# Kernel optimization log

Measured on AMD Instinct MI355X. Metric: run time of the kernel, lower is better.

The kernel has to match this reference:

```python
"""Hybrid interleaved diffusion / flow-matching trunk over latent tokens with an un-noised context prefix.

Layer i uses token mixer (i mod 3): 0 = bidirectional chunkwise mLSTM, 1 = windowed GQA with sink logits,
2 = differential attention. Every layer is followed by a squared-ReLU MLP. All sub-layers are adaLN-modulated
(latent tokens by SiLU(c), context tokens by SiLU(c_ctx), through the same per-layer linear map).

Inputs:  x (BATCH, SEQ, D_MODEL), c (BATCH, D_MODEL), ctx (BATCH, CTX_LEN, D_MODEL), c_ctx (D_MODEL,), weights.
Output:  latent stream (BATCH, SEQ, D_MODEL) after the final RMSNorm.
"""
import math
import jax
import jax.numpy as jnp
from jax import lax

D_MODEL = 1024
BATCH = 8
SEQ = 2048
DEPTH = 4

GRID_W = 64
CTX_LEN = 256
N_MIXERS = 3
D_FF = 4 * D_MODEL
NORM_EPS = 1e-6
ROPE_BASE = 10000.0

A_HEADS = 8
A_DQK = D_MODEL // (2 * A_HEADS)
A_DV = D_MODEL // A_HEADS
A_CHUNK = 128
A_IN = 2 * A_HEADS * A_DQK + A_HEADS * A_DV + D_MODEL + 4 * A_HEADS

SWA_HEADS = 16
SWA_KV_HEADS = 4
SWA_DH = D_MODEL // SWA_HEADS
SWA_GROUP = SWA_HEADS // SWA_KV_HEADS
WINDOW = 128
SWA_BLOCK = WINDOW
SWA_IN = (SWA_HEADS + 2 * SWA_KV_HEADS) * SWA_DH

DIFF_HEADS = 8
DIFF_DH = D_MODEL // (2 * DIFF_HEADS)
DIFF_DV = 2 * DIFF_DH
DIFF_BLOCK = 128
DIFF_IN = 4 * DIFF_HEADS * DIFF_DH + DIFF_HEADS * DIFF_DV

N_MLSTM = (DEPTH + N_MIXERS - 1) // N_MIXERS
N_SWA = (DEPTH + N_MIXERS - 2) // N_MIXERS
N_DIFF = (DEPTH + N_MIXERS - 3) // N_MIXERS


F32 = jnp.float32


def _rms_norm(x, g):
    xf = x.astype(F32)
    y = xf * lax.rsqrt(jnp.mean(xf * xf, axis=-1, keepdims=True) + NORM_EPS)
    return (y * g.astype(F32)).astype(x.dtype)


def _modulate(x, shift, scale):
    return x * (1.0 + scale) + shift


def _sq_relu_mlp(u, w1, w2):
    return jnp.square(jax.nn.relu(u @ w1)) @ w2


def _axial_rope_tables(n_tok, head_dim):
    """2-D axial rotary angles: first quarter of frequencies use the row, second quarter the column."""
    rows = n_tok // GRID_W
    row = jnp.repeat(jnp.arange(rows, dtype=jnp.int32), GRID_W).astype(F32)
    col = jnp.tile(jnp.arange(GRID_W, dtype=jnp.int32), rows).astype(F32)
    quarter = head_dim // 4
    inv = ROPE_BASE ** (-jnp.arange(quarter, dtype=F32) / quarter)
    ang = jnp.concatenate([row[:, None] * inv, col[:, None] * inv], axis=-1)
    return jnp.cos(ang), jnp.sin(ang)


def _apply_rope(x, cos, sin):
    """x: (B, T, H, dh); rotate pairs (j, j + dh/2)."""
    half = x.shape[-1] // 2
    x1, x2 = x[..., :half], x[..., half:]
    cs = cos[:, None, :].astype(x.dtype)
    sn = sin[:, None, :].astype(x.dtype)
    return jnp.concatenate([x1 * cs - x2 * sn, x1 * sn + x2 * cs], axis=-1)


def _to_chunks(t):
    """(B, T, H, ...) -> (B, H, n_chunks, A_CHUNK, ...)."""
    bsz, n, h = t.shape[:3]
    t = t.reshape((bsz, n // A_CHUNK, A_CHUNK, h) + t.shape[3:])
    return jnp.moveaxis(t, 3, 1)


def _from_chunks(t):
    """(B, H, n_chunks, A_CHUNK, ...) -> (B, T, H, ...)."""
    t = jnp.moveaxis(t, 1, 3)
    return t.reshape((t.shape[0], t.shape[1] * t.shape[2]) + t.shape[3:])


def _mlstm_direction(q, k, v, log_i, log_f, state, need_out):
    """One causal-in-scan-order mLSTM pass in chunkwise-parallel stabilised form.
    q,k: (B,T,H,A_DQK) f32; v: (B,T,H,A_DV) f32; log_i, log_f: (B,T,H) f32.
    state = (C (B,H,A_DQK,A_DV), n (B,H,A_DQK), m (B,H)), true values = stored * exp(m).
    Returns (h (B,T,H,A_DV) or None, final state)."""
    k_c, v_c = _to_chunks(k), _to_chunks(v)
    li, lf = _to_chunks(log_i), _to_chunks(log_f)
    b = jnp.cumsum(lf, axis=-1)
    b_last = b[..., -1]
    a = b_last[..., None] - b + li
    g = jnp.max(a, axis=-1)
    w = jnp.exp(a - g[..., None])
    kv = jnp.einsum("bhcs,bhcsd,bhcse->bhcde", w, k_c, v_c)
    kn = jnp.einsum("bhcs,bhcsd->bhcd", w, k_c)

    def step(carry, xs):
        c_st, n_st, m_st = carry
        bl, gj, kvj, knj = xs
        m_new = jnp.maximum(bl + m_st, gj)
        decay = jnp.exp(bl + m_st - m_new)
        inject = jnp.exp(gj - m_new)
        c_new = decay[..., None, None] * c_st + inject[..., None, None] * kvj
        n_new = decay[..., None] * n_st + inject[..., None] * knj
        return (c_new, n_new, m_new), (c_st, n_st, m_st)

    xs = (jnp.moveaxis(b_last, 2, 0), jnp.moveaxis(g, 2, 0), jnp.moveaxis(kv, 2, 0), jnp.moveaxis(kn, 2, 0))
    final, starts = lax.scan(step, state, xs)
    if not need_out:
        return None, final
    c0 = jnp.moveaxis(starts[0], 0, 2)
    n0 = jnp.moveaxis(starts[1], 0, 2)
    m0 = jnp.moveaxis(starts[2], 0, 2)
    q_c = _to_chunks(q)
    L = q_c.shape[-2]
    d = b[..., :, None] - b[..., None, :] + li[..., None, :]
    d = jnp.where(jnp.tril(jnp.ones((L, L), dtype=bool)), d, -jnp.inf)
    inter = b + m0[..., None]
    m_t = jnp.maximum(jnp.max(d, axis=-1), inter)
    wq = jnp.exp(d - m_t[..., None]) * jnp.einsum("bhctd,bhcsd->bhcts", q_c, k_c)
    carry_w = jnp.exp(inter - m_t)
    num = jnp.einsum("bhcts,bhcse->bhcte", wq, v_c) + carry_w[..., None] * jnp.einsum("bhctd,bhcde->bhcte", q_c, c0)
    den = jnp.sum(wq, axis=-1) + carry_w * jnp.einsum("bhctd,bhcd->bhct", q_c, n0)
    h = num / jnp.maximum(jnp.abs(den), jnp.exp(-m_t))[..., None]
    return _from_chunks(h), final


def _mlstm_mixer(u_ctx, u_lat, w_in, gate_b, head_norm, w_out, need_ctx):
    qk = A_HEADS * A_DQK
    vd = A_HEADS * A_DV
    splits = [qk, 2 * qk, 2 * qk + vd, 2 * qk + vd + D_MODEL]

    def project(u):
        bsz, n = u.shape[:2]
        q, k, v, o, gates = jnp.split(u @ w_in, splits, axis=-1)
        q = q.astype(F32).reshape(bsz, n, A_HEADS, A_DQK)
        k = k.astype(F32).reshape(bsz, n, A_HEADS, A_DQK) * (A_DQK ** -0.5)
        v = v.astype(F32).reshape(bsz, n, A_HEADS, A_DV)
        gates = gates.astype(F32).reshape(bsz, n, 4, A_HEADS) + gate_b.astype(F32)
        fwd = (gates[:, :, 0], jax.nn.log_sigmoid(gates[:, :, 1]))
        bwd = (gates[:, :, 2], jax.nn.log_sigmoid(gates[:, :, 3]))
        return q, k, v, o, fwd, bwd

    def flip(t):
        return jnp.flip(t, axis=1)

    cq, ck, cv, co, cf, cb = project(u_ctx)
    lq, lk, lv, lo, lf, lb = project(u_lat)
    bsz = u_lat.shape[0]
    zero = (jnp.zeros((bsz, A_HEADS, A_DQK, A_DV), F32), jnp.zeros((bsz, A_HEADS, A_DQK), F32),
            jnp.zeros((bsz, A_HEADS), F32))
    hcf, st_f = _mlstm_direction(cq, ck, cv, cf[0], cf[1], zero, need_ctx)
    hcb, st_b = _mlstm_direction(flip(cq), flip(ck), flip(cv), flip(cb[0]), flip(cb[1]), zero, need_ctx)
    hlf, _ = _mlstm_direction(lq, lk, lv, lf[0], lf[1], st_f, True)
    hlb, _ = _mlstm_direction(flip(lq), flip(lk), flip(lv), flip(lb[0]), flip(lb[1]), st_b, True)

    def finish(hf, hb, o):
        hs = hf + flip(hb)
        hn = hs * lax.rsqrt(jnp.mean(hs * hs, axis=-1, keepdims=True) + NORM_EPS)
        hn = hn * head_norm.astype(F32).reshape(A_HEADS, A_DV)
        bsz_, n = hs.shape[:2]
        return (hn.reshape(bsz_, n, vd).astype(o.dtype) * jax.nn.sigmoid(o)) @ w_out

    y_lat = finish(hlf, hlb, lo)
    y_ctx = finish(hcf, hcb, co) if need_ctx else None
    return y_lat, y_ctx


def _swa_mixer(u_ctx, u_lat, w_in, sink, w_out, cos, sin, need_ctx):
    scale = SWA_DH ** -0.5
    sink_g = sink.astype(F32).reshape(SWA_KV_HEADS, SWA_GROUP)[:, :, None]

    def project(u):
        bsz, n = u.shape[:2]
        q, k, v = jnp.split(u @ w_in, [SWA_HEADS * SWA_DH, (SWA_HEADS + SWA_KV_HEADS) * SWA_DH], axis=-1)
        return (q.reshape(bsz, n, SWA_HEADS, SWA_DH), k.reshape(bsz, n, SWA_KV_HEADS, SWA_DH),
                v.reshape(bsz, n, SWA_KV_HEADS, SWA_DH))

    cq, ck, cv = project(u_ctx)
    lq, lk, lv = project(u_lat)
    lq = _apply_rope(lq, cos, sin)
    lk = _apply_rope(lk, cos, sin)
    bsz, n_tok = u_lat.shape[:2]
    nb = n_tok // SWA_BLOCK
    kp = jnp.pad(lk, ((0, 0), (SWA_BLOCK, SWA_BLOCK), (0, 0), (0, 0)))
    vp = jnp.pad(lv, ((0, 0), (SWA_BLOCK, SWA_BLOCK), (0, 0), (0, 0)))
    q_blocks = jnp.moveaxis(lq.reshape(bsz, nb, SWA_BLOCK, SWA_KV_HEADS, SWA_GROUP, SWA_DH), 1, 0)
    q_idx = jnp.arange(SWA_BLOCK)[:, None]
    k_idx = jnp.arange(3 * SWA_BLOCK)[None, :]
    rel = k_idx - SWA_BLOCK - q_idx

    def block(args):
        j, qb = args
        kb = lax.dynamic_slice_in_dim(kp, j * SWA_BLOCK, 3 * SWA_BLOCK, axis=1)
        vb = lax.dynamic_slice_in_dim(vp, j * SWA_BLOCK, 3 * SWA_BLOCK, axis=1)
        kpos = j * SWA_BLOCK - SWA_BLOCK + k_idx
        valid = (jnp.abs(rel) <= WINDOW) & (kpos >= 0) & (kpos < n_tok)
        s_lat = jnp.einsum("bqhgd,bkhd->bhgqk", qb, kb).astype(F32) * scale
        s_lat = jnp.where(valid, s_lat, -jnp.inf)
        s_ctx = jnp.einsum("bqhgd,bchd->bhgqc", qb, ck).astype(F32) * scale
        m = jnp.maximum(jnp.maximum(jnp.max(s_lat, -1), jnp.max(s_ctx, -1)), sink_g)
        p_lat = jnp.exp(s_lat - m[..., None])
        p_ctx = jnp.exp(s_ctx - m[..., None])
        den = jnp.sum(p_lat, -1) + jnp.sum(p_ctx, -1) + jnp.exp(sink_g - m)
        o = jnp.einsum("bhgqk,bkhd->bqhgd", p_lat, vb) + jnp.einsum("bhgqc,bchd->bqhgd", p_ctx, cv)
        return o / jnp.moveaxis(den, 3, 1)[..., None]

    o_lat = lax.map(block, (jnp.arange(nb), q_blocks))
    o_lat = jnp.moveaxis(o_lat, 0, 1).reshape(bsz, n_tok, SWA_HEADS * SWA_DH)
    y_lat = o_lat.astype(u_lat.dtype) @ w_out
    if not need_ctx:
        return y_lat, None
    n_ctx = u_ctx.shape[1]
    cqg = cq.reshape(bsz, n_ctx, SWA_KV_HEADS, SWA_GROUP, SWA_DH)
    s = jnp.einsum("bqhgd,bchd->bhgqc", cqg, ck).astype(F32) * scale
    m = jnp.maximum(jnp.max(s, -1), sink_g)
    p = jnp.exp(s - m[..., None])
    den = jnp.sum(p, -1) + jnp.exp(sink_g - m)
    o_ctx = jnp.einsum("bhgqc,bchd->bqhgd", p, cv) / jnp.moveaxis(den, 3, 1)[..., None]
    y_ctx = o_ctx.reshape(bsz, n_ctx, SWA_HEADS * SWA_DH).astype(u_ctx.dtype) @ w_out
    return y_lat, y_ctx


def _diff_mixer(u_ctx, u_lat, w_in, lam_q1, lam_k1, lam_q2, lam_k2, head_norm, w_out, cos, sin,
                layer_idx, need_ctx):
    scale = DIFF_DH ** -0.5
    lam_init = 0.8 - 0.6 * math.exp(-0.3 * layer_idx)
    lam = (jnp.exp(jnp.sum(lam_q1.astype(F32) * lam_k1.astype(F32)))
           - jnp.exp(jnp.sum(lam_q2.astype(F32) * lam_k2.astype(F32))) + lam_init)
    qk = 2 * DIFF_HEADS * DIFF_DH

    def project(u, rope):
        bsz, n = u.shape[:2]
        q, k, v = jnp.split(u @ w_in, [qk, 2 * qk], axis=-1)
        q = q.reshape(bsz, n, 2 * DIFF_HEADS, DIFF_DH)
        k = k.reshape(bsz, n, 2 * DIFF_HEADS, DIFF_DH)
        if rope:
            q = _apply_rope(q, cos, sin)
            k = _apply_rope(k, cos, sin)
        return (q.reshape(bsz, n, DIFF_HEADS, 2, DIFF_DH), k.reshape(bsz, n, DIFF_HEADS, 2, DIFF_DH),
                v.reshape(bsz, n, DIFF_HEADS, DIFF_DV))

    def finish(o, dtype):
        od = o[:, :, :, 0] - lam * o[:, :, :, 1]
        od = od * lax.rsqrt(jnp.mean(od * od, axis=-1, keepdims=True) + NORM_EPS)
        od = od * head_norm.astype(F32).reshape(DIFF_HEADS, DIFF_DV) * (1.0 - lam_init)
        bsz, n = od.shape[:2]
        return od.reshape(bsz, n, DIFF_HEADS * DIFF_DV).astype(dtype) @ w_out

    cq, ck, cv = project(u_ctx, False)
    lq, lk, lv = project(u_lat, True)
    bsz, n_tok = u_lat.shape[:2]
    nb = n_tok // DIFF_BLOCK
    q_blocks = jnp.moveaxis(lq.reshape(bsz, nb, DIFF_BLOCK, DIFF_HEADS, 2, DIFF_DH), 1, 0)

    def block(qb):
        s_lat = jnp.einsum("bqhmd,bkhmd->bhmqk", qb, lk).astype(F32) * scale
        s_ctx = jnp.einsum("bqhmd,bchmd->bhmqc", qb, ck).astype(F32) * scale
        mx = jnp.maximum(jnp.max(s_lat, -1), jnp.max(s_ctx, -1))[..., None]
        p_lat = jnp.exp(s_lat - mx)
        p_ctx = jnp.exp(s_ctx - mx)
        den = jnp.sum(p_lat, -1) + jnp.sum(p_ctx, -1)
        o = jnp.einsum("bhmqk,bkhe->bqhme", p_lat, lv) + jnp.einsum("bhmqc,bche->bqhme", p_ctx, cv)
        return o / jnp.moveaxis(den, 3, 1)[..., None]

    o_lat = lax.map(block, q_blocks)
    o_lat = jnp.moveaxis(o_lat, 0, 1).reshape(bsz, n_tok, DIFF_HEADS, 2, DIFF_DV)
    y_lat = finish(o_lat, u_lat.dtype)
    if not need_ctx:
        return y_lat, None
    s = jnp.einsum("bqhmd,bkhmd->bhmqk", cq, ck).astype(F32) * scale
    a = jax.nn.softmax(s, axis=-1)
    o_ctx = jnp.einsum("bhmqk,bkhe->bqhme", a, cv)
    return y_lat, finish(o_ctx, u_ctx.dtype)


def setup_inputs(seed: int = 0) -> dict:
    key = jax.random.key(seed)
    ks = jax.random.split(key, 25)
    D = D_MODEL

    def nrm(k, shape, scale):
        return jax.random.normal(k, shape, F32) * scale

    forget_bias = jnp.linspace(3.0, 6.0, A_HEADS, dtype=F32)
    zeros_h = jnp.zeros((A_HEADS,), F32)
    gate_base = jnp.stack([zeros_h, forget_bias, zeros_h, forget_bias])
    return {
        "x": nrm(ks[0], (BATCH, SEQ, D), 1.0),
        "c": nrm(ks[1], (BATCH, D), 1.0),
        "ctx": nrm(ks[2], (BATCH, CTX_LEN, D), 1.0),
        "c_ctx": nrm(ks[3], (D,), 1.0),
        "ada_w": nrm(ks[4], (DEPTH, D, 6 * D), 0.5 * D ** -0.5),
        "ada_b": nrm(ks[5], (DEPTH, 6 * D), 0.02),
        "norm_mix": 1.0 + nrm(ks[6], (DEPTH, D), 0.02),
        "norm_ffn": 1.0 + nrm(ks[7], (DEPTH, D), 0.02),
        "ffn_w1": nrm(ks[8], (DEPTH, D, D_FF), D ** -0.5),
        "ffn_w2": nrm(ks[9], (DEPTH, D_FF, D), D_FF ** -0.5),
        "mlstm_w_in": nrm(ks[10], (N_MLSTM, D, A_IN), D ** -0.5),
        "mlstm_gate_b": gate_base + nrm(ks[11], (N_MLSTM, 4, A_HEADS), 0.1),
        "mlstm_head_norm": 1.0 + nrm(ks[12], (N_MLSTM, A_HEADS * A_DV), 0.02),
        "mlstm_w_out": nrm(ks[13], (N_MLSTM, A_HEADS * A_DV, D), (A_HEADS * A_DV) ** -0.5),
        "swa_w_in": nrm(ks[14], (N_SWA, D, SWA_IN), D ** -0.5),
        "swa_sink": nrm(ks[15], (N_SWA, SWA_HEADS), 0.5),
        "swa_w_out": nrm(ks[16], (N_SWA, SWA_HEADS * SWA_DH, D), (SWA_HEADS * SWA_DH) ** -0.5),
        "diff_w_in": nrm(ks[17], (N_DIFF, D, DIFF_IN), D ** -0.5),
        "diff_lambda_q1": nrm(ks[18], (N_DIFF, DIFF_DH), 0.1),
        "diff_lambda_k1": nrm(ks[19], (N_DIFF, DIFF_DH), 0.1),
        "diff_lambda_q2": nrm(ks[20], (N_DIFF, DIFF_DH), 0.1),
        "diff_lambda_k2": nrm(ks[21], (N_DIFF, DIFF_DH), 0.1),
        "diff_head_norm": 1.0 + nrm(ks[22], (N_DIFF, DIFF_HEADS * DIFF_DV), 0.02),
        "diff_w_out": nrm(ks[23], (N_DIFF, DIFF_HEADS * DIFF_DV, D), (DIFF_HEADS * DIFF_DV) ** -0.5),
        "final_norm": 1.0 + nrm(ks[24], (D,), 0.02),
    }


def reference(x, c, ctx, c_ctx, ada_w, ada_b, norm_mix, norm_ffn, ffn_w1, ffn_w2,
              mlstm_w_in, mlstm_gate_b, mlstm_head_norm, mlstm_w_out,
              swa_w_in, swa_sink, swa_w_out,
              diff_w_in, diff_lambda_q1, diff_lambda_k1, diff_lambda_q2, diff_lambda_k2,
              diff_head_norm, diff_w_out, final_norm):
    n_tok = x.shape[1]
    cos_s, sin_s = _axial_rope_tables(n_tok, SWA_DH)
    cos_d, sin_d = _axial_rope_tables(n_tok, DIFF_DH)
    cond_lat = jax.nn.silu(c)[:, None, :]
    cond_ctx = jax.nn.silu(c_ctx)[None, None, :]
    h, hc = x, ctx
    for i in range(DEPTH):
        kind, slot = i % N_MIXERS, i // N_MIXERS
        need_ctx = i < DEPTH - 1
        mod_l = jnp.split(cond_lat @ ada_w[i] + ada_b[i], 6, axis=-1)
        mod_c = jnp.split(cond_ctx @ ada_w[i] + ada_b[i], 6, axis=-1)
        u = _modulate(_rms_norm(h, norm_mix[i]), mod_l[0], mod_l[1])
        uc = _modulate(_rms_norm(hc, norm_mix[i]), mod_c[0], mod_c[1])
        if kind == 0:
            y, yc = _mlstm_mixer(uc, u, mlstm_w_in[slot], mlstm_gate_b[slot], mlstm_head_norm[slot],
                                 mlstm_w_out[slot], need_ctx)
        elif kind == 1:
            y, yc = _swa_mixer(uc, u, swa_w_in[slot], swa_sink[slot], swa_w_out[slot], cos_s, sin_s, need_ctx)
        else:
            y, yc = _diff_mixer(uc, u, diff_w_in[slot], diff_lambda_q1[slot], diff_lambda_k1[slot],
                                diff_lambda_q2[slot], diff_lambda_k2[slot], diff_head_norm[slot],
                                diff_w_out[slot], cos_d, sin_d, i, need_ctx)
        h = h + mod_l[2] * y
        h = h + mod_l[5] * _sq_relu_mlp(_modulate(_rms_norm(h, norm_ffn[i]), mod_l[3], mod_l[4]),
                                        ffn_w1[i], ffn_w2[i])
        if need_ctx:
            hc = hc + mod_c[2] * yc
            hc = hc + mod_c[5] * _sq_relu_mlp(_modulate(_rms_norm(hc, norm_ffn[i]), mod_c[3], mod_c[4]),
                                              ffn_w1[i], ffn_w2[i])
    return _rms_norm(h, final_norm)
```

## Files before the change

### kernel.hip

```cpp
#include <hip/hip_runtime.h>
#include <hip/hip_cooperative_groups.h>
#include <cstdio>
#include <cstdint>
namespace cg = cooperative_groups;
namespace pg8 {
#define PG8_LAS __attribute__((address_space(3)))
typedef unsigned short bf16_t;
typedef short bf16x8 __attribute__((ext_vector_type(8)));
typedef float f32x4 __attribute__((ext_vector_type(4)));
typedef unsigned u32x4 __attribute__((ext_vector_type(4)));
constexpr int BM = 256, BK = 64, HALF = 128, HTB = HALF * BK * 2  , STAGE_BYTES = 8 * HTB, NXCD = 8, WGM = 8;

__host__ __device__ __forceinline__ int lds_byte(int r, int c) { const int st = (r >> 4) * 2 + (c >> 5), rr = r & 15, cc = c & 31, ob = rr * 64 + cc * 2; return st * 1024 + (ob ^ (((ob >> 9) & 1) << 5)); }
__host__ __device__ __forceinline__ void stage_rc(int b, int& R, int& C) { const int st = b / 1024, sb = b % 1024, swz = sb ^ (((sb >> 9) & 1) << 5); R = (st >> 1) * 16 + swz / 64; C = (st & 1) * 32 + (swz % 64) / 2; }
__host__ __device__ __forceinline__ int perm32(int rho) { const int n = rho >> 4, i = rho & 15; return 8 * (i >> 2) + 4 * n + (i & 3); }

struct Unit { int pm, pn, pk; };
struct Gemm { const bf16_t* A; const bf16_t* Bt; int M, N, K, ldk; };

struct StaticOrder {
    int nM, nN, nwg, G, c;
    __host__ __device__ void init(int M, int N, int G_, int c_) { nM = M / BM; nN = N / BM; nwg = nM * nN; G = G_; c = c_; }
    __host__ __device__ bool next(int i, Unit& u) const {
        const long L = (long)i * G + c; if (L >= nwg) return false;
        int wgid = (int)L; { const int q = nwg / NXCD, r = nwg % NXCD, xcd = wgid % NXCD, off = wgid / NXCD; wgid = (xcd < r ? xcd * (q + 1) : r * (q + 1) + (xcd - r) * q) + off; }
        const int nig = WGM * nN, gid = wgid / nig, fm = gid * WGM, gsz = (nM - fm) < WGM ? (nM - fm) : WGM;
        u.pm = fm + ((wgid % nig) % gsz); u.pn = (wgid % nig) / gsz; u.pk = 0; return true;
    }
    __device__ __forceinline__ void a_ready(const Unit&) const {}
    __device__ __forceinline__ void done(const Unit&) const {}
};

struct SplitOrder {
    int nM, nN, nS, nwg, G, c;
    __host__ __device__ void init(int M, int N, int nS_, int G_, int c_) { nM = M / BM; nN = N / BM; nS = nS_; nwg = nM * nN * nS; G = G_; c = c_; }
    __host__ __device__ bool next(int i, Unit& u) const {
        const long L = (long)i * G + c; if (L >= nwg) return false;
        const int w = (int)L; u.pk = w % nS; const int t = w / nS; u.pn = t % nN; u.pm = t / nN; return true;
    }
    __device__ __forceinline__ void a_ready(const Unit&) const {}
    __device__ __forceinline__ void done(const Unit&) const {}
};

__device__ __forceinline__ unsigned cvt_pk_bf16(float lo, float hi) { unsigned r; asm volatile("v_cvt_pk_bf16_f32 %0, %1, %2" : "=v"(r) : "v"(lo), "v"(hi)); return r; }
template <class Epi, class Sched, bool ALIGN_EPI = false, bool SP2 = false>
__device__ __forceinline__ void gemm_phase(PG8_LAS unsigned char* lds, const Gemm g, const Sched& S, const Epi& E) {
    int tid_o = threadIdx.x; asm volatile("" : "+v"(tid_o)); const int tid = tid_o, wid = __builtin_amdgcn_readfirstlane(tid >> 6), lane = tid & 63, wr = wid >> 2, wc = wid & 3, fr = lane & 15, fq = lane >> 4;
    const int K = g.K, nt = K / BK, LDK = g.ldk;
    unsigned voffA[2], voffB[2];
#pragma unroll
    for (int i = 0; i < 2; ++i) { int R, C; stage_rc(tid * 16 + i * 8192, R, C); const int Rb = Epi::PERM ? ((R & ~31) + perm32(R & 31)) : R;
        voffA[i] = (unsigned)(R * LDK + C) * 2u; voffB[i] = (unsigned)(Rb * LDK + C) * 2u; }
    const size_t kstep = (size_t)(BK * 2);
    const size_t hstep = (size_t)HALF * LDK * 2;
    const size_t tstep = 2 * hstep;
    const unsigned ldsw = (unsigned)wid * 1024u;
    const int aoff = lds_byte(wr * 64 + fr, fq * 8), boff = lds_byte(wc * 32 + fr, fq * 8);
#define PG8_SA(b, h) (((b) * 2 + (h)) * HTB)
#define PG8_SB(b, h) ((4 + (b) * 2 + (h)) * HTB)
#define PG8_STAGE(bufoff, gbase, voff) do { _Pragma("unroll") for (int _i = 0; _i < 2; ++_i) \
        __builtin_amdgcn_global_load_lds((const unsigned*)((const char*)(gbase) + (voff)[_i]), (PG8_LAS unsigned*)(lds + (bufoff) + ldsw + _i * 8192), 16, 0, 0); } while (0)
#define PG8_LDA(dst, b, h) do { _Pragma("unroll") for (int m = 0; m < 4; ++m) _Pragma("unroll") for (int k = 0; k < 2; ++k) dst[m][k] = *(const PG8_LAS bf16x8*)(lds + PG8_SA(b, h) + aoff + m * 2048 + k * 1024); } while (0)
#define PG8_LDB(dst, b, h) do { _Pragma("unroll") for (int n = 0; n < 2; ++n) _Pragma("unroll") for (int k = 0; k < 2; ++k) dst[n][k] = *(const PG8_LAS bf16x8*)(lds + PG8_SB(b, h) + boff + n * 2048 + k * 1024); } while (0)
#define PG8_MMA(ai, bj, At, Bt) do { __builtin_amdgcn_s_setprio(1); _Pragma("unroll") for (int m = 0; m < 4; ++m) _Pragma("unroll") for (int n = 0; n < 2; ++n) _Pragma("unroll") for (int k = 0; k < 2; ++k) \
        acc[ai][bj][m][n] = __builtin_amdgcn_mfma_f32_16x16x32_bf16(Bt[n][k], At[m][k], acc[ai][bj][m][n], 0, 0, 0); __builtin_amdgcn_s_setprio(0); } while (0)
#define PG8_WAIT_V(n) asm volatile("s_waitcnt vmcnt(" #n ")" ::: "memory")
#define PG8_WAIT_L(n) asm volatile("s_waitcnt lgkmcnt(" #n ")" ::: "memory")
#define PG8_BAR __builtin_amdgcn_s_barrier()
#define PG8_SCHED __builtin_amdgcn_sched_barrier(0)
    Unit cur, nxt; int ui = 0;
    if (!S.next(0, cur)) return;
    f32x4 acc[2][2][4][2];
#pragma unroll
    for (int a = 0; a < 2; ++a)
#pragma unroll
        for (int b = 0; b < 2; ++b)
#pragma unroll
            for (int m = 0; m < 4; ++m)
#pragma unroll
                for (int n = 0; n < 2; ++n) acc[a][b][m][n] = (f32x4){0.f, 0.f, 0.f, 0.f};
    bf16x8 At[4][2], B0[2][2], B1[2][2];
    const char* cA = (const char*)g.A + (size_t)cur.pm * tstep + (size_t)cur.pk * K * 2; const char* cB = (const char*)g.Bt + (size_t)cur.pn * tstep + (size_t)cur.pk * K * 2;
    S.a_ready(cur);
    if constexpr (SP2) {
        PG8_STAGE(PG8_SB(0, 0), cB, voffB); PG8_STAGE(PG8_SB(0, 1), cB + hstep, voffB); PG8_STAGE(PG8_SA(0, 0), cA, voffA); PG8_STAGE(PG8_SA(0, 1), cA + hstep, voffA);
        if (wr == 1) PG8_BAR;
        PG8_WAIT_V(2); PG8_BAR;
        PG8_STAGE(PG8_SB(1, 0), cB + kstep, voffB); PG8_STAGE(PG8_SA(1, 0), cA + kstep, voffA); PG8_STAGE(PG8_SB(1, 1), cB + hstep + kstep, voffB);
        PG8_WAIT_V(6); PG8_BAR;
    } else {
        PG8_STAGE(PG8_SB(0, 0), cB, voffB); PG8_STAGE(PG8_SA(0, 0), cA, voffA); PG8_STAGE(PG8_SB(0, 1), cB + hstep, voffB); PG8_STAGE(PG8_SA(0, 1), cA + hstep, voffA);
        if (wr == 1) PG8_BAR;
        PG8_WAIT_V(4); PG8_BAR;
        PG8_STAGE(PG8_SB(1, 0), cB + kstep, voffB); PG8_STAGE(PG8_SA(1, 0), cA + kstep, voffA); PG8_STAGE(PG8_SB(1, 1), cB + hstep + kstep, voffB);
        PG8_WAIT_V(6); PG8_BAR;
    }
    for (;;) {
        const bool has_next = S.next(ui + 1, nxt);
        const char* nA = has_next ? (const char*)g.A + (size_t)nxt.pm * tstep + (size_t)nxt.pk * K * 2 : cA; const char* nB = has_next ? (const char*)g.Bt + (size_t)nxt.pn * tstep + (size_t)nxt.pk * K * 2 : cB;
        for (int t = 0; t < nt; t += 2) {
            const bool last = (t == nt - 2);
            const char* a1 = cA + (size_t)(t + 1) * kstep;
            const char* a2 = last ? nA : cA + (size_t)(t + 2) * kstep; const char* b2 = last ? nB : cB + (size_t)(t + 2) * kstep;
            const char* a3 = a2 + kstep; const char* b3 = b2 + kstep;
            if (last && has_next) S.a_ready(nxt);
            if constexpr (SP2) {
            PG8_LDB(B0, 0, 0); PG8_LDB(B1, 0, 1); PG8_SCHED; PG8_LDA(At, 0, 0); PG8_STAGE(PG8_SA(1, 1), a1 + hstep, voffA);
            PG8_WAIT_V(8); PG8_WAIT_L(0); PG8_BAR; PG8_MMA(0, 0, At, B0); PG8_MMA(0, 1, At, B1); PG8_BAR; PG8_SCHED;
            PG8_LDA(At, 0, 1); PG8_STAGE(PG8_SB(0, 0), b2, voffB); PG8_STAGE(PG8_SB(0, 1), b2 + hstep, voffB); PG8_STAGE(PG8_SA(0, 0), a2, voffA);
            PG8_WAIT_V(8); PG8_WAIT_L(0); PG8_BAR; PG8_MMA(1, 0, At, B0); PG8_MMA(1, 1, At, B1); PG8_BAR; PG8_SCHED;
            PG8_LDB(B0, 1, 0); PG8_LDB(B1, 1, 1); PG8_SCHED; PG8_LDA(At, 1, 0); PG8_STAGE(PG8_SA(0, 1), a2 + hstep, voffA);
            PG8_WAIT_V(8); PG8_WAIT_L(0); PG8_BAR; PG8_MMA(0, 0, At, B0); PG8_MMA(0, 1, At, B1); PG8_BAR; PG8_SCHED;
            PG8_LDA(At, 1, 1); PG8_STAGE(PG8_SB(1, 0), b3, voffB); PG8_STAGE(PG8_SB(1, 1), b3 + hstep, voffB); PG8_STAGE(PG8_SA(1, 0), a3, voffA);
            PG8_WAIT_V(8); PG8_WAIT_L(0); PG8_BAR; PG8_MMA(1, 0, At, B0); PG8_MMA(1, 1, At, B1); PG8_BAR; PG8_SCHED;
            } else {
            PG8_LDB(B0, 0, 0); PG8_SCHED; PG8_LDA(At, 0, 0); PG8_STAGE(PG8_SA(1, 1), a1 + hstep, voffA);
            PG8_WAIT_L(8); PG8_BAR; PG8_WAIT_L(0); PG8_MMA(0, 0, At, B0); PG8_BAR; PG8_SCHED;
            PG8_LDB(B1, 0, 1); PG8_STAGE(PG8_SB(0, 0), b2, voffB);
            PG8_BAR; PG8_WAIT_L(0); PG8_MMA(0, 1, At, B1); PG8_BAR;
            PG8_LDA(At, 0, 1); PG8_STAGE(PG8_SA(0, 0), a2, voffA);
            PG8_BAR; PG8_WAIT_L(0); PG8_MMA(1, 0, At, B0); PG8_BAR; PG8_SCHED;
            PG8_STAGE(PG8_SB(0, 1), b2 + hstep, voffB);
            PG8_WAIT_V(6); PG8_BAR; PG8_MMA(1, 1, At, B1); PG8_BAR;
            PG8_LDB(B0, 1, 0); PG8_SCHED; PG8_LDA(At, 1, 0); PG8_STAGE(PG8_SA(0, 1), a2 + hstep, voffA);
            PG8_WAIT_L(8); PG8_BAR; PG8_WAIT_L(0); PG8_MMA(0, 0, At, B0); PG8_BAR; PG8_SCHED;
            PG8_LDB(B1, 1, 1); PG8_STAGE(PG8_SB(1, 0), b3, voffB);
            PG8_BAR; PG8_WAIT_L(0); PG8_MMA(0, 1, At, B1); PG8_BAR;
            PG8_LDA(At, 1, 1); PG8_STAGE(PG8_SA(1, 0), a3, voffA);
            PG8_BAR; PG8_WAIT_L(0); PG8_MMA(1, 0, At, B0); PG8_BAR; PG8_SCHED;
            PG8_STAGE(PG8_SB(1, 1), b3 + hstep, voffB);
            PG8_WAIT_V(6); PG8_BAR; PG8_MMA(1, 1, At, B1); PG8_BAR;
            }
        }
        if constexpr (ALIGN_EPI) { if (wr == 0) PG8_BAR; }
        if constexpr (!Epi::AFTER_DRAIN) { E(acc, cur, wr, wc, fr, fq); S.done(cur); }
        if (!has_next) break;
#pragma unroll
        for (int a = 0; a < 2; ++a)
#pragma unroll
            for (int b = 0; b < 2; ++b)
#pragma unroll
                for (int m = 0; m < 4; ++m)
#pragma unroll
                    for (int n = 0; n < 2; ++n) acc[a][b][m][n] = (f32x4){0.f, 0.f, 0.f, 0.f};
        cur = nxt; cA = nA; cB = nB; ++ui;
        if constexpr (ALIGN_EPI) { if (wr == 1) PG8_BAR; }
    }
    PG8_WAIT_V(0);
    if constexpr (!ALIGN_EPI) { if (wr == 0) PG8_BAR; }
    PG8_BAR;
    if constexpr (Epi::AFTER_DRAIN) { E.fused(acc, cur, wr, wc, fr, fq, lds, wid, lane); S.done(cur); }
#undef PG8_SA
#undef PG8_SB
#undef PG8_STAGE
#undef PG8_LDA
#undef PG8_LDB
#undef PG8_MMA
#undef PG8_WAIT_V
#undef PG8_WAIT_L
#undef PG8_BAR
#undef PG8_SCHED
}
}
using pg8::bf16_t; using pg8::bf16x8; using pg8::f32x4; using pg8::u32x4;
#define LAS __attribute__((address_space(3)))
#define DI __device__ __forceinline__
typedef short s16x4 __attribute__((ext_vector_type(4)));
typedef short v4i16_t __attribute__((ext_vector_type(4)));
typedef float f32x16 __attribute__((ext_vector_type(16)));
typedef float f32x2_t __attribute__((ext_vector_type(2)));
typedef __bf16 bf16x2_t __attribute__((ext_vector_type(2)));
typedef unsigned u32x2 __attribute__((ext_vector_type(2)));
#define MFMA32(a, b, c) __builtin_amdgcn_mfma_f32_32x32x16_bf16((a), (b), (c), 0, 0, 0)

constexpr int DM = 1024, NB = 8, SEQ = 2048, CTX = 256, DEPTH = 4, DFF = 4096;
constexpr int MLAT = NB * SEQ, MCTX = NB * CTX, MTOT = MLAT + MCTX;
constexpr int NIN_A = 3328, NIN_B = 1536, NIN_C = 3072;
constexpr float EPS = 1e-6f;
constexpr size_t MiB = 1u << 20;
constexpr size_t WS_BARW = 1 * MiB + 768 * 1024;
constexpr size_t WS_MODS = 0, WS_ROPE = 1 * MiB, WS_HC = 2 * MiB, WS_WIN = 10 * MiB, WS_WOUT = 17 * MiB, WS_W1 = 19 * MiB, WS_W2 = 27 * MiB,
                 WS_ABUF = 36 * MiB, WS_BIG = 72 * MiB, WS_HF = 216 * MiB, WS_HB = 252 * MiB, WS_END = 288 * MiB;
constexpr int LDS_BYTES = 147456;
constexpr int NTHREADS = 512;

struct Params { const float* in[25]; float* out; unsigned char* ws; int ph_lo, ph_hi; };

DI unsigned pk2(float lo, float hi) { f32x2_t v = {lo, hi}; bf16x2_t b = __builtin_convertvector(v, bf16x2_t); return __builtin_bit_cast(unsigned, b); }
DI float bflo(unsigned u) { return __uint_as_float(u << 16); }
DI float bfhi(unsigned u) { return __uint_as_float(u & 0xffff0000u); }
DI float bf1(unsigned short u) { return __uint_as_float(((unsigned)u) << 16); }
DI float wave_sum(float v) {
#pragma unroll
    for (int o = 1; o < 64; o <<= 1) v += __shfl_xor(v, o);
    return v;
}
DI int crow(int i, int h) { return (i & 3) + 8 * (i >> 2) + 4 * h; }
DI s16x4 vtr(const LAS char* p) { return __builtin_bit_cast(s16x4, __builtin_amdgcn_ds_read_tr16_b64_v4i16((LAS v4i16_t*)p)); }
DI bf16x8 cat8(s16x4 lo, s16x4 hi) { return __builtin_shufflevector(lo, hi, 0, 1, 2, 3, 4, 5, 6, 7); }
template <int S> DI bf16x8 packP(const f32x16& x) {
    u32x4 p; p.x = pk2(x[8 * S + 0], x[8 * S + 1]); p.y = pk2(x[8 * S + 2], x[8 * S + 3]); p.z = pk2(x[8 * S + 4], x[8 * S + 5]); p.w = pk2(x[8 * S + 6], x[8 * S + 7]);
    return __builtin_bit_cast(bf16x8, p);
}
#define LDS_WAIT() asm volatile("s_waitcnt lgkmcnt(0)" ::: "memory")

struct EpiQKV {
    static constexpr bool PERM = true, AFTER_DRAIN = false;
    bf16_t* O; int ldc; int rope_cols; const float* rope;
    DI void operator()(const f32x4 (&acc)[2][2][4][2], const pg8::Unit& u, int wr, int wc, int fr, int fq) const {
        const int row0 = u.pm * 256 + wr * 64 + fr, col0 = u.pn * 256 + wc * 32 + 8 * fq;
        const bool do_rope = (u.pn * 256 < rope_cols) && (u.pm < 64);
#pragma unroll
        for (int ai = 0; ai < 2; ++ai)
#pragma unroll
            for (int m = 0; m < 4; ++m) {
                const int row = row0 + ai * 128 + m * 16; bf16_t* rowp = O + (size_t)row * ldc + col0; const int t = row & 2047;
#pragma unroll
                for (int bj = 0; bj < 2; ++bj) {
                    f32x4 v0 = acc[ai][bj][m][0], v1 = acc[ai][bj][m][1];
                    if (do_rope) {
                        const int j0 = ((col0 + bj * 128) & 63) >> 1;
                        const f32x4 cs0 = *(const f32x4*)(rope + (size_t)(t * 32 + j0) * 2), cs1 = *(const f32x4*)(rope + (size_t)(t * 32 + j0) * 2 + 4);
                        f32x4 r0, r1;
                        r0[0] = v0[0] * cs0[0] - v0[1] * cs0[1]; r0[1] = v0[0] * cs0[1] + v0[1] * cs0[0];
                        r0[2] = v0[2] * cs0[2] - v0[3] * cs0[3]; r0[3] = v0[2] * cs0[3] + v0[3] * cs0[2];
                        r1[0] = v1[0] * cs1[0] - v1[1] * cs1[1]; r1[1] = v1[0] * cs1[1] + v1[1] * cs1[0];
                        r1[2] = v1[2] * cs1[2] - v1[3] * cs1[3]; r1[3] = v1[2] * cs1[3] + v1[3] * cs1[2];
                        v0 = r0; v1 = r1;
                    }
                    u32x4 w; w.x = pk2(v0[0], v0[1]); w.y = pk2(v0[2], v0[3]); w.z = pk2(v1[0], v1[1]); w.w = pk2(v1[2], v1[3]);
                    *(u32x4*)(rowp + bj * 128) = w;
                }
            }
    }
};
struct EpiSqRelu {
    static constexpr bool PERM = true, AFTER_DRAIN = false;
    bf16_t* O; int ldc;
    DI void operator()(const f32x4 (&acc)[2][2][4][2], const pg8::Unit& u, int wr, int wc, int fr, int fq) const {
        const int row0 = u.pm * 256 + wr * 64 + fr, col0 = u.pn * 256 + wc * 32 + 8 * fq;
#pragma unroll
        for (int ai = 0; ai < 2; ++ai)
#pragma unroll
            for (int m = 0; m < 4; ++m) {
                bf16_t* rowp = O + (size_t)(row0 + ai * 128 + m * 16) * ldc + col0;
#pragma unroll
                for (int bj = 0; bj < 2; ++bj) {
                    f32x4 v0 = acc[ai][bj][m][0], v1 = acc[ai][bj][m][1];
#pragma unroll
                    for (int e = 0; e < 4; ++e) { float a = fmaxf(v0[e], 0.f), b = fmaxf(v1[e], 0.f); v0[e] = a * a; v1[e] = b * b; }
                    u32x4 w; w.x = pk2(v0[0], v0[1]); w.y = pk2(v0[2], v0[3]); w.z = pk2(v1[0], v1[1]); w.w = pk2(v1[2], v1[3]);
                    *(u32x4*)(rowp + bj * 128) = w;
                }
            }
    }
};
struct EpiResid {
    static constexpr bool PERM = true, AFTER_DRAIN = false;
    float* hlat; float* hctx; const float* gate_base; float gscale;
    DI void operator()(const f32x4 (&acc)[2][2][4][2], const pg8::Unit& u, int wr, int wc, int fr, int fq) const {
        const int idx = u.pm < 64 ? (u.pm >> 3) : 8;
        float* hb = u.pm < 64 ? hlat + (size_t)u.pm * 256 * DM : hctx + (size_t)(u.pm - 64) * 256 * DM;
        const int col0 = u.pn * 256 + wc * 32 + 8 * fq;
        const float* gp = gate_base + idx * 6144 + col0;
        float* rowp0 = hb + (size_t)(wr * 64 + fr) * DM + col0;
#pragma unroll
        for (int bj = 0; bj < 2; ++bj)
#pragma unroll
            for (int n = 0; n < 2; ++n) {
                const f32x4 g = *(const f32x4*)(gp + bj * 128 + 4 * n) * gscale;
#pragma unroll
                for (int ai = 0; ai < 2; ++ai)
#pragma unroll
                    for (int m = 0; m < 4; ++m) {
                        float* p = rowp0 + (size_t)(ai * 128 + m * 16) * DM + bj * 128 + 4 * n;
                        f32x4 h0 = *(f32x4*)p; h0 = h0 + g * acc[ai][bj][m][n]; *(f32x4*)p = h0;
                    }
            }
    }
};

struct EpiPartial {
    static constexpr bool PERM = true, AFTER_DRAIN = false;
    float* part; int rows;
    DI void operator()(const f32x4 (&acc)[2][2][4][2], const pg8::Unit& u, int wr, int wc, int fr, int fq) const {
        float* base = part + ((size_t)u.pk * rows + u.pm * 256 + wr * 64 + fr) * DM + u.pn * 256 + wc * 32 + 8 * fq;
#pragma unroll
        for (int ai = 0; ai < 2; ++ai)
#pragma unroll
            for (int m = 0; m < 4; ++m)
#pragma unroll
                for (int bj = 0; bj < 2; ++bj) { float* p = base + (size_t)(ai * 128 + m * 16) * DM + bj * 128; *(f32x4*)p = acc[ai][bj][m][0]; *(f32x4*)(p + 4) = acc[ai][bj][m][1]; }
    }
};

DI void norm_row(float* hrow, const float* g, const float* shift, const float* scale, bf16_t* orow, int lane, const float* part, int nsplit, size_t pstride, const float* pgate) {
    const f32x4* xr = (const f32x4*)hrow + lane;
    f32x4 v[4]; float s = 0.f;
#pragma unroll
    for (int j = 0; j < 4; ++j) v[j] = xr[64 * j];
    if (part) {
#pragma unroll
        for (int j = 0; j < 4; ++j) { f32x4 a = ((const f32x4*)part)[lane + 64 * j];
            for (int q = 1; q < nsplit; ++q) a = a + ((const f32x4*)(part + q * pstride))[lane + 64 * j];
            v[j] = v[j] + ((const f32x4*)pgate)[lane + 64 * j] * a; ((f32x4*)hrow)[lane + 64 * j] = v[j]; }
    }
#pragma unroll
    for (int j = 0; j < 4; ++j) s += (v[j][0] * v[j][0] + v[j][1] * v[j][1]) + (v[j][2] * v[j][2] + v[j][3] * v[j][3]);
    const float rstd = 1.f / sqrtf(wave_sum(s) * (1.f / DM) + EPS);
    u32x2* o8 = (u32x2*)orow + lane;
#pragma unroll
    for (int j = 0; j < 4; ++j) {
        const f32x4 gg = ((const f32x4*)g)[lane + 64 * j];
        f32x4 y = v[j] * rstd * gg;
        const f32x4 sh = ((const f32x4*)shift)[lane + 64 * j], sc = ((const f32x4*)scale)[lane + 64 * j]; y = y * (sc + 1.f) + sh;
        u32x2 w; w.x = pk2(y[0], y[1]); w.y = pk2(y[2], y[3]); o8[64 * j] = w;
    }
}
struct ConvDesc { const float* W; bf16_t* WT; int K, Nsrc, Ndst, rope_cols, sc_lo, sc_hi; };
DI void conv_item(const ConvDesc& d, LAS float* scr, int item, int lane) {
    const int nblk = d.Ndst / 32, kb = item / nblk, nb = item % nblk, k0 = 64 * kb, n0 = 32 * nb;
    const int q = lane & 31, nd = n0 + q;
    int ns = nd;
    if (nd < d.rope_cols) { const int head = nd >> 6, p = nd & 63; ns = head * 64 + (p >> 1) + 32 * (p & 1); }
    const bool valid = ns < d.Nsrc;
    const float scl = (nd >= d.sc_lo && nd < d.sc_hi) ? 0.125f : 1.f;
    const float* src = d.W + (size_t)k0 * d.Nsrc + (valid ? ns : 0);
#pragma unroll 8
    for (int i = 0; i < 32; ++i) { const int kk = 2 * i + (lane >> 5); const float w = src[(size_t)kk * d.Nsrc]; scr[kk * 33 + q] = valid ? w * scl : 0.f; }
    LDS_WAIT();
    const int c = lane & 7;
#pragma unroll
    for (int j = 0; j < 4; ++j) {
        const int n = (lane >> 3) + 8 * j; const LAS float* s = scr + (8 * c) * 33 + n;
        u32x4 o; o.x = pk2(s[0 * 33], s[1 * 33]); o.y = pk2(s[2 * 33], s[3 * 33]); o.z = pk2(s[4 * 33], s[5 * 33]); o.w = pk2(s[6 * 33], s[7 * 33]);
        *(u32x4*)(d.WT + (size_t)(n0 + n) * d.K + k0 + 8 * c) = o;
    }
    LDS_WAIT();
}
#define XB_TMO      128
#define XB_XCNT(j)  (256  + 64 * (j))
#define XB_XSUB(j)  (1280 + 64 * (j))
#define XB_XGEN(j)  (2304 + 64 * (j))
#define XB_TOP      3328
#define XB_TOPGEN   3392
#define XCD_BAR_WORDS 3456
#define XB_SPIN_CAP (1u << 18)

__device__ __forceinline__ unsigned xb_ld(unsigned* p)              { return __hip_atomic_load(p, __ATOMIC_RELAXED, __HIP_MEMORY_SCOPE_AGENT); }
__device__ __forceinline__ unsigned xb_add(unsigned* p, unsigned v) { return __hip_atomic_fetch_add(p, v, __ATOMIC_RELAXED, __HIP_MEMORY_SCOPE_AGENT); }
__device__ __forceinline__ unsigned xb_xcc_id() { return (unsigned)__builtin_amdgcn_s_getreg((3 << 11) | 20) & 0xFu; }
#define XB_SPIN(cond, bar) do { unsigned _sp = 0; while (cond) { __builtin_amdgcn_s_sleep(1); \
    if ((++_sp & 255u) == 0u) { if (xb_ld(&(bar)[XB_TMO])) break; if (_sp > XB_SPIN_CAP) { atomicAdd(&(bar)[XB_TMO], 1u); break; } } } } while (0)

struct XcdBarrier {
    unsigned* bar; unsigned x;
    volatile __attribute__((address_space(3))) unsigned* st;
};

__device__ __forceinline__ XcdBarrier xcd_barrier_post(unsigned* bar, volatile __attribute__((address_space(3))) unsigned* st) {
    XcdBarrier b; b.bar = bar; b.x = xb_xcc_id(); b.st = st;
    if (threadIdx.x == 0) (void)xb_add(&bar[XB_XCNT(b.x)], 1u);
    return b;
}
__device__ __forceinline__ void xcd_barrier_complete(unsigned* bar, unsigned x, unsigned& nloc, unsigned& nx) {
    const unsigned G = gridDim.x * gridDim.y * gridDim.z;
    unsigned sum, cnt, mine, sp = 0u;
    for (;;) {
        sum = 0u; cnt = 0u; mine = 0u;
#pragma unroll
        for (unsigned j = 0; j < 16; ++j) { const unsigned c = xb_ld(&bar[XB_XCNT(j)]); sum += c; cnt += (c > 0u) ? 1u : 0u; mine = (j == x) ? c : mine; }
        if (sum == G) break;
        __builtin_amdgcn_s_sleep(1);
        if ((++sp & 255u) == 0u) { if (xb_ld(&bar[XB_TMO])) break; if (sp > XB_SPIN_CAP) { atomicAdd(&bar[XB_TMO], 1u); break; } }
    }
    nloc = mine > 0u ? mine : 1u; nx = cnt > 0u ? cnt : 1u;
}

__device__ __forceinline__ void xcd_barrier(const XcdBarrier& b) {
    asm volatile("s_waitcnt vmcnt(0)" ::: "memory");
    __syncthreads();
    if (threadIdx.x == 0) {
        unsigned* bar = b.bar;
        __builtin_amdgcn_s_waitcnt(0);
        unsigned nloc = b.st[0], nx = b.st[1];
        if (nloc == 0u) { xcd_barrier_complete(bar, b.x, nloc, nx); b.st[0] = nloc; b.st[1] = nx; }
        const unsigned old = xb_add(&bar[XB_XSUB(b.x)], 1u);
        const unsigned gen = old / nloc;
        if (old + 1u == (gen + 1u) * nloc) {
            __builtin_amdgcn_fence(__ATOMIC_RELEASE, "agent");
            asm volatile("s_waitcnt vmcnt(0)" ::: "memory");
            const unsigned og = xb_add(&bar[XB_TOP], 1u);
            const unsigned tg = og / nx;
            if (og + 1u == (tg + 1u) * nx) xb_add(&bar[XB_TOPGEN], 1u);
            else XB_SPIN(xb_ld(&bar[XB_TOPGEN]) == tg, bar);
            __builtin_amdgcn_fence(__ATOMIC_ACQUIRE, "agent");
            xb_add(&bar[XB_XGEN(b.x)], 1u);
            asm volatile("s_waitcnt vmcnt(0)" ::: "memory");
        } else {
            XB_SPIN(xb_ld(&bar[XB_XGEN(b.x)]) == gen, bar);
            __builtin_amdgcn_fence(__ATOMIC_ACQUIRE, "agent");
            asm volatile("s_waitcnt vmcnt(0)" ::: "memory");
        }
    }
    __syncthreads();
}
DI void swa_phase(LAS char* lds, const bf16_t* QKV, bf16_t* Obuf, const float* sink, bool need_ctx) {
    int tid_ = threadIdx.x; asm volatile("" : "+v"(tid_)); const int tid = tid_, lane = tid & 63, w = __builtin_amdgcn_readfirstlane(tid >> 6), r = lane & 31, h = lane >> 5;
    const int g = w >> 1, th = w & 1;
    const int i16 = lane & 15, q4 = i16 >> 2, p4 = i16 & 3, g1 = (lane >> 4) & 1;
    LAS char* Kimg = lds; LAS char* Vimg = lds + 9216;
    const int srow = tid >> 3, piece = tid & 7;
    const int nunits = 1024 + (need_ctx ? 128 : 0);
    for (int u = blockIdx.x; u < nunits; u += gridDim.x) {
        int b, kvh, qrow0, t0 = 0, c_lo = 0, n_lat = 0;
        if (u < 1024) { b = u >> 7; kvh = (u >> 5) & 3; t0 = (u & 31) * 64; qrow0 = b * SEQ + t0;
            c_lo = t0 == 0 ? 2 : (t0 == 64 ? 1 : 0); int c_hi = (2176 - t0) / 64; if (c_hi > 5) c_hi = 5; n_lat = c_hi - c_lo; }
        else { const int v = u - 1024; b = v >> 4; kvh = (v >> 2) & 3; qrow0 = MLAT + b * CTX + (v & 3) * 64; }
        const int n = n_lat + 4;
        const int qrow = qrow0 + 32 * th + r, hq = kvh * 4 + g;
        bf16x8 qf[4];
#pragma unroll
        for (int s = 0; s < 4; ++s) qf[s] = *(const bf16x8*)(QKV + (size_t)qrow * NIN_B + hq * 64 + 16 * s + 8 * h);
        float m = sink[hq], l = (h == 0) ? 1.f : 0.f;
        f32x16 O[2];
#pragma unroll
        for (int i = 0; i < 16; ++i) { O[0][i] = 0.f; O[1][i] = 0.f; }
        u32x4 kreg, vreg;
        { const int base = (0 < n_lat) ? b * SEQ + t0 - 128 + 64 * c_lo : MLAT + b * CTX;
          const bf16_t* gp = QKV + (size_t)(base + srow) * NIN_B + kvh * 64 + piece * 8; kreg = *(const u32x4*)(gp + 1024); vreg = *(const u32x4*)(gp + 1280); }
        for (int i = 0; i < n; ++i) {
            __syncthreads();
            *(LAS u32x4*)(Kimg + srow * 144 + piece * 16) = kreg; *(LAS u32x4*)(Vimg + srow * 144 + piece * 16) = vreg;
            __syncthreads();
            if (i + 1 < n) { const int ii = i + 1; const int base = (ii < n_lat) ? b * SEQ + t0 - 128 + 64 * (c_lo + ii) : MLAT + b * CTX + 64 * (ii - n_lat);
                const bf16_t* gp = QKV + (size_t)(base + srow) * NIN_B + kvh * 64 + piece * 8; kreg = *(const u32x4*)(gp + 1024); vreg = *(const u32x4*)(gp + 1280); }
            const bool masked = i < n_lat; const int kpos0 = t0 - 128 + 64 * (c_lo + i), qp = t0 + 32 * th + r;
#pragma unroll
            for (int tile = 0; tile < 2; ++tile) {
                f32x16 S;
#pragma unroll
                for (int e = 0; e < 16; ++e) S[e] = 0.f;
#pragma unroll
                for (int s = 0; s < 4; ++s) { const bf16x8 kf = *(const LAS bf16x8*)(Kimg + (32 * tile + r) * 144 + (16 * s + 8 * h) * 2); S = MFMA32(kf, qf[s], S); }
                if (masked) {
#pragma unroll
                    for (int e = 0; e < 16; ++e) { const int d = kpos0 + 32 * tile + crow(e, h) - qp; if (d > 128 || d < -128) S[e] = -INFINITY; }
                }
                float tmax = S[0];
#pragma unroll
                for (int e = 1; e < 16; ++e) tmax = fmaxf(tmax, S[e]);
                tmax = fmaxf(tmax, __shfl_xor(tmax, 32));
                const float mn = fmaxf(m, tmax), alpha = __expf(m - mn); m = mn;
                float ls = 0.f;
#pragma unroll
                for (int e = 0; e < 16; ++e) { S[e] = __expf(S[e] - mn); ls += S[e]; }
                l = l * alpha + ls;
#pragma unroll
                for (int e = 0; e < 16; ++e) { O[0][e] *= alpha; O[1][e] *= alpha; }
                const bf16x8 pf0 = packP<0>(S), pf1 = packP<1>(S);
#pragma unroll
                for (int blk = 0; blk < 2; ++blk) {
                    const LAS char* vp = Vimg + (32 * tile + 4 * h + q4) * 144 + 2 * (32 * blk + 16 * g1) + 8 * p4;
                    const bf16x8 vf0 = cat8(vtr(vp), vtr(vp + 8 * 144)), vf1 = cat8(vtr(vp + 16 * 144), vtr(vp + 24 * 144));
                    O[blk] = MFMA32(vf0, pf0, O[blk]); O[blk] = MFMA32(vf1, pf1, O[blk]);
                }
            }
        }
        const float inv = 1.f / (l + __shfl_xor(l, 32));
        bf16_t* orow = Obuf + (size_t)qrow * DM + hq * 64 + 4 * h;
#pragma unroll
        for (int blk = 0; blk < 2; ++blk)
#pragma unroll
            for (int ig = 0; ig < 4; ++ig) { u32x2 o; o.x = pk2(O[blk][4 * ig] * inv, O[blk][4 * ig + 1] * inv); o.y = pk2(O[blk][4 * ig + 2] * inv, O[blk][4 * ig + 3] * inv);
                *(u32x2*)(orow + 32 * blk + 8 * ig) = o; }
    }
    __syncthreads();
}

DI void diff_phase(LAS char* lds, const bf16_t* QKV, bf16_t* Obuf, const float* hnorm, float lam, float one_m_lam_init, bool need_ctx) {
    int tid_ = threadIdx.x; asm volatile("" : "+v"(tid_)); const int tid = tid_, lane = tid & 63, w = __builtin_amdgcn_readfirstlane(tid >> 6), r = lane & 31, h = lane >> 5;
    const int mp = w >> 2, tb = w & 3;
    const int i16 = lane & 15, q4 = i16 >> 2, p4 = i16 & 3, g1 = (lane >> 4) & 1;
    LAS char* Kimg = lds; LAS char* Vimg = lds + 17408;
    LAS float* X = (LAS float*)(lds + 34816);
    const int srow = tid >> 3, piece = tid & 7;
    const int nunits = 1024 + (need_ctx ? 128 : 0);
    for (int u = blockIdx.x; u < nunits; u += gridDim.x) {
        int b, hh, qrow0, n_lat;
        if (u < 1024) { b = u >> 7; hh = (u >> 4) & 7; qrow0 = b * SEQ + (u & 15) * 128; n_lat = 32; }
        else { const int v = u - 1024; b = v >> 4; hh = (v >> 1) & 7; qrow0 = MLAT + b * CTX + (v & 1) * 128; n_lat = 0; }
        const int n = n_lat + 4;
        const int qrow = qrow0 + 32 * tb + r;
        bf16x8 qf[4];
#pragma unroll
        for (int s = 0; s < 4; ++s) qf[s] = *(const bf16x8*)(QKV + (size_t)qrow * NIN_C + (hh * 2 + mp) * 64 + 16 * s + 8 * h);
        float m = -INFINITY, l = 0.f;
        f32x16 O[4];
#pragma unroll
        for (int bk = 0; bk < 4; ++bk)
#pragma unroll
            for (int i = 0; i < 16; ++i) O[bk][i] = 0.f;
        u32x4 kreg[2], vreg[2];
        { const int base = (0 < n_lat) ? b * SEQ : MLAT + b * CTX;
          const bf16_t* gp = QKV + (size_t)(base + srow) * NIN_C + hh * 128 + piece * 8;
          kreg[0] = *(const u32x4*)(gp + 1024); kreg[1] = *(const u32x4*)(gp + 1024 + 64); vreg[0] = *(const u32x4*)(gp + 2048); vreg[1] = *(const u32x4*)(gp + 2048 + 64); }
        for (int i = 0; i < n; ++i) {
            __syncthreads();
            *(LAS u32x4*)(Kimg + srow * 272 + piece * 16) = kreg[0]; *(LAS u32x4*)(Kimg + srow * 272 + 128 + piece * 16) = kreg[1];
            *(LAS u32x4*)(Vimg + srow * 272 + piece * 16) = vreg[0]; *(LAS u32x4*)(Vimg + srow * 272 + 128 + piece * 16) = vreg[1];
            __syncthreads();
            if (i + 1 < n) { const int ii = i + 1; const int base = (ii < n_lat) ? b * SEQ + 64 * ii : MLAT + b * CTX + 64 * (ii - n_lat);
                const bf16_t* gp = QKV + (size_t)(base + srow) * NIN_C + hh * 128 + piece * 8;
                kreg[0] = *(const u32x4*)(gp + 1024); kreg[1] = *(const u32x4*)(gp + 1024 + 64); vreg[0] = *(const u32x4*)(gp + 2048); vreg[1] = *(const u32x4*)(gp + 2048 + 64); }
#pragma unroll
            for (int tile = 0; tile < 2; ++tile) {
                f32x16 S;
#pragma unroll
                for (int e = 0; e < 16; ++e) S[e] = 0.f;
#pragma unroll
                for (int s = 0; s < 4; ++s) { const bf16x8 kf = *(const LAS bf16x8*)(Kimg + (32 * tile + r) * 272 + mp * 128 + (16 * s + 8 * h) * 2); S = MFMA32(kf, qf[s], S); }
                float tmax = S[0];
#pragma unroll
                for (int e = 1; e < 16; ++e) tmax = fmaxf(tmax, S[e]);
                tmax = fmaxf(tmax, __shfl_xor(tmax, 32));
                const float mn = fmaxf(m, tmax), alpha = __expf(m - mn); m = mn;
                float ls = 0.f;
#pragma unroll
                for (int e = 0; e < 16; ++e) { S[e] = __expf(S[e] - mn); ls += S[e]; }
                l = l * alpha + ls;
#pragma unroll
                for (int bk = 0; bk < 4; ++bk)
#pragma unroll
                    for (int e = 0; e < 16; ++e) O[bk][e] *= alpha;
                const bf16x8 pf0 = packP<0>(S), pf1 = packP<1>(S);
#pragma unroll
                for (int blk = 0; blk < 4; ++blk) {
                    const LAS char* vp = Vimg + (32 * tile + 4 * h + q4) * 272 + 2 * (32 * blk + 16 * g1) + 8 * p4;
                    const bf16x8 vf0 = cat8(vtr(vp), vtr(vp + 8 * 272)), vf1 = cat8(vtr(vp + 16 * 272), vtr(vp + 24 * 272));
                    O[blk] = MFMA32(vf0, pf0, O[blk]); O[blk] = MFMA32(vf1, pf1, O[blk]);
                }
            }
        }
        const float inv = 1.f / (l + __shfl_xor(l, 32));
        if (mp == 1) {
#pragma unroll
            for (int blk = 0; blk < 4; ++blk)
#pragma unroll
                for (int e = 0; e < 16; ++e) X[(tb * 128 + 32 * blk + crow(e, h)) * 32 + r] = O[blk][e] * inv;
        }
        __syncthreads();
        if (mp == 0) {
            float ss = 0.f;
#pragma unroll
            for (int blk = 0; blk < 4; ++blk)
#pragma unroll
                for (int e = 0; e < 16; ++e) { const float od = O[blk][e] * inv - lam * X[(tb * 128 + 32 * blk + crow(e, h)) * 32 + r]; O[blk][e] = od; ss += od * od; }
            ss += __shfl_xor(ss, 32);
            const float rstd = one_m_lam_init / sqrtf(ss * (1.f / 128.f) + EPS);
            bf16_t* orow = Obuf + (size_t)qrow * DM + hh * 128 + 4 * h; const float* hn = hnorm + hh * 128 + 4 * h;
#pragma unroll
            for (int blk = 0; blk < 4; ++blk)
#pragma unroll
                for (int ig = 0; ig < 4; ++ig) { const f32x4 gn = *(const f32x4*)(hn + 32 * blk + 8 * ig);
                    u32x2 o; o.x = pk2(O[blk][4 * ig] * rstd * gn[0], O[blk][4 * ig + 1] * rstd * gn[1]); o.y = pk2(O[blk][4 * ig + 2] * rstd * gn[2], O[blk][4 * ig + 3] * rstd * gn[3]);
                    *(u32x2*)(orow + 32 * blk + 8 * ig) = o; }
        }
    }
    __syncthreads();
}
DI void mlstm_scan(LAS char* lds, const bf16_t* QKV, const float* gate_b, bf16_t* HF, bf16_t* HB, bool need_ctx) {
    int tid_ = threadIdx.x; asm volatile("" : "+v"(tid_)); const int tid = tid_, lane = tid & 63, w = __builtin_amdgcn_readfirstlane(tid >> 6), r = lane & 31, h = lane >> 5;
    const int tb = w & 3, dvh = w >> 2, dvb = w & 3, db = w >> 2;
    const int i16 = lane & 15, q4 = i16 >> 2, p4 = i16 & 3, g1 = (lane >> 4) & 1;
    LAS char* Qimg = lds;
    LAS char* Kimg = lds + 18432;
    LAS char* Vimg = lds + 36864;
    LAS char* Cimg = lds + 71680;
    LAS float* bvec = (LAS float*)(lds + 89088);
    LAS float* evec = bvec + 128;
    LAS float* cvec = bvec + 256;
    LAS float* n0 = bvec + 384;
    LAS float* npart = bvec + 448;
    LAS float* scal = bvec + 960;
    for (int it = blockIdx.x; it < 128; it += gridDim.x) {
        const int b = it >> 4, hh = (it >> 1) & 7, dir = it & 1;
        const float gb_i = gate_b[(2 * dir) * 8 + hh], gb_f = gate_b[(2 * dir + 1) * 8 + hh];
        bf16_t* HO = dir ? HB : HF;
        f32x16 Cacc;
#pragma unroll
        for (int e = 0; e < 16; ++e) Cacc[e] = 0.f;
        const int srow = tid >> 2, pc = tid & 3;
        u32x4 qreg[2], kreg[2], vreg[4]; float raw_i = 0.f, raw_f = 0.f;
#define ML_BASE(ci) ((ci) < 2 ? MLAT + b * CTX + 128 * (dir ? 1 - (ci) : (ci)) : b * SEQ + 128 * (dir ? 15 - ((ci) - 2) : ((ci) - 2)))
#define ML_LOAD(ci) do { const int base_ = ML_BASE(ci); const int grow_ = dir ? base_ + 127 - srow : base_ + srow; \
            const bf16_t* gp_ = QKV + (size_t)grow_ * NIN_A + hh * 64 + pc * 8; \
            qreg[0] = *(const u32x4*)(gp_); qreg[1] = *(const u32x4*)(gp_ + 32); kreg[0] = *(const u32x4*)(gp_ + 512); kreg[1] = *(const u32x4*)(gp_ + 512 + 32); \
            const bf16_t* gv_ = QKV + (size_t)grow_ * NIN_A + 1024 + hh * 128 + pc * 8; \
            vreg[0] = *(const u32x4*)(gv_); vreg[1] = *(const u32x4*)(gv_ + 32); vreg[2] = *(const u32x4*)(gv_ + 64); vreg[3] = *(const u32x4*)(gv_ + 96); \
            if (tid < 128) { const int gr2_ = dir ? base_ + 127 - tid : base_ + tid; const bf16_t* gg_ = QKV + (size_t)gr2_ * NIN_A + 3072 + (2 * dir) * 8 + hh; raw_i = bf1(gg_[0]); raw_f = bf1(gg_[8]); } } while (0)
        ML_LOAD(0);
        __syncthreads();
        for (int ci = 0; ci < 18; ++ci) {
            *(LAS u32x4*)(Qimg + srow * 144 + pc * 16) = qreg[0]; *(LAS u32x4*)(Qimg + srow * 144 + 64 + pc * 16) = qreg[1];
            *(LAS u32x4*)(Kimg + srow * 144 + pc * 16) = kreg[0]; *(LAS u32x4*)(Kimg + srow * 144 + 64 + pc * 16) = kreg[1];
#pragma unroll
            for (int k = 0; k < 4; ++k) *(LAS u32x4*)(Vimg + srow * 272 + 64 * k + pc * 16) = vreg[k];
            if (tid < 128) { const float xf = raw_f + gb_f; evec[tid] = raw_i + gb_i; bvec[tid] = fminf(xf, 0.f) - log1pf(__expf(-fabsf(xf))); }
#pragma unroll
            for (int ig = 0; ig < 4; ++ig) { u32x2 o; o.x = pk2(Cacc[4 * ig], Cacc[4 * ig + 1]); o.y = pk2(Cacc[4 * ig + 2], Cacc[4 * ig + 3]);
                *(LAS u32x2*)(Cimg + (32 * db + r) * 272 + 2 * (32 * dvb + 8 * ig + 4 * h)) = o; }
            if (tid < 64) { float nn = 0.f; if (ci > 0) { const float dec = __expf(scal[0] - scal[1]); nn = dec * n0[tid];
#pragma unroll
                    for (int p = 0; p < 8; ++p) nn += npart[p * 64 + tid]; }
                n0[tid] = nn; }
            __syncthreads();
            if (w == 0) {
                const float m0 = (ci > 0) ? scal[2] + scal[1] : 0.f;
                const float lf0 = bvec[2 * lane], lf1 = bvec[2 * lane + 1], li0 = evec[2 * lane], li1 = evec[2 * lane + 1];
                const float s2 = lf0 + lf1; float inc = s2;
#pragma unroll
                for (int o = 1; o < 64; o <<= 1) { const float v = __shfl_up(inc, o); if (lane >= o) inc += v; }
                const float b0 = inc - s2 + lf0, b1 = inc;
                const float e0 = li0 - b0, e1 = li1 - b1;
                float mx = fmaxf(e0, e1);
#pragma unroll
                for (int o = 1; o < 64; o <<= 1) { const float v = __shfl_up(mx, o); if (lane >= o) mx = fmaxf(mx, v); }
                float ex = __shfl_up(mx, 1); if (lane == 0) ex = -INFINITY;
                const float M0 = fmaxf(ex, e0), M1 = mx;
                LDS_WAIT();
                bvec[2 * lane] = b0; bvec[2 * lane + 1] = b1; evec[2 * lane] = e0; evec[2 * lane + 1] = e1;
                cvec[2 * lane] = fmaxf(M0, m0); cvec[2 * lane + 1] = fmaxf(M1, m0);
                if (lane == 63) { scal[0] = m0; scal[1] = fmaxf(M1, m0); scal[2] = b1; }
            }
            __syncthreads();
            if (ci + 1 < 18) ML_LOAD(ci + 1);
            const float m0 = scal[0], c127 = scal[1];
            {
                const int t = 32 * tb + r;
                const float c_t = cvec[t], b_t = bvec[t], cw = __expf(m0 - c_t);
                bf16x8 qf[4];
#pragma unroll
                for (int ks = 0; ks < 4; ++ks) qf[ks] = *(const LAS bf16x8*)(Qimg + t * 144 + (16 * ks + 8 * h) * 2);
                f32x16 acc[2];
#pragma unroll
                for (int e = 0; e < 16; ++e) { acc[0][e] = 0.f; acc[1][e] = 0.f; }
                float dn = 0.f;
#pragma unroll
                for (int ks = 0; ks < 4; ++ks) {
#pragma unroll
                    for (int blk = 0; blk < 2; ++blk) {
                        const LAS char* cp = Cimg + (16 * ks + 8 * h + q4) * 272 + 2 * (64 * dvh + 32 * blk + 16 * g1) + 8 * p4;
                        const bf16x8 cf = cat8(vtr(cp), vtr(cp + 4 * 272));
                        acc[blk] = MFMA32(cf, qf[ks], acc[blk]);
                    }
                    const u32x4 qu = __builtin_bit_cast(u32x4, qf[ks]); const LAS float* np = n0 + 16 * ks + 8 * h;
                    dn += bflo(qu.x) * np[0] + bfhi(qu.x) * np[1] + bflo(qu.y) * np[2] + bfhi(qu.y) * np[3] + bflo(qu.z) * np[4] + bfhi(qu.z) * np[5] + bflo(qu.w) * np[6] + bfhi(qu.w) * np[7];
                }
                dn += __shfl_xor(dn, 32);
#pragma unroll
                for (int e = 0; e < 16; ++e) { acc[0][e] *= cw; acc[1][e] *= cw; }
                float dsum = 0.f;
                for (int st = 0; st <= tb; ++st) {
                    f32x16 S;
#pragma unroll
                    for (int e = 0; e < 16; ++e) S[e] = 0.f;
#pragma unroll
                    for (int ks = 0; ks < 4; ++ks) { const bf16x8 kf = *(const LAS bf16x8*)(Kimg + (32 * st + r) * 144 + (16 * ks + 8 * h) * 2); S = MFMA32(kf, qf[ks], S); }
#pragma unroll
                    for (int e = 0; e < 16; ++e) { const int s = 32 * st + crow(e, h); const float wgt = (s <= t) ? __expf(evec[s] - c_t) : 0.f; S[e] *= wgt; dsum += S[e]; }
                    const bf16x8 pf0 = packP<0>(S), pf1 = packP<1>(S);
#pragma unroll
                    for (int blk = 0; blk < 2; ++blk) {
                        const LAS char* vp = Vimg + (32 * st + 4 * h + q4) * 272 + 2 * (64 * dvh + 32 * blk + 16 * g1) + 8 * p4;
                        const bf16x8 vf0 = cat8(vtr(vp), vtr(vp + 8 * 272)), vf1 = cat8(vtr(vp + 16 * 272), vtr(vp + 24 * 272));
                        acc[blk] = MFMA32(vf0, pf0, acc[blk]); acc[blk] = MFMA32(vf1, pf1, acc[blk]);
                    }
                }
                dsum += __shfl_xor(dsum, 32);
                const float den = dsum + cw * dn;
                const float inv = 1.f / fmaxf(fabsf(den), __expf(-(b_t + c_t)));
                if (ci >= 2 || need_ctx) {
                    const int base = ML_BASE(ci); const int orow_i = dir ? base + 127 - t : base + t;
                    bf16_t* orow = HO + (size_t)orow_i * DM + hh * 128 + 64 * dvh + 4 * h;
#pragma unroll
                    for (int blk = 0; blk < 2; ++blk)
#pragma unroll
                        for (int ig = 0; ig < 4; ++ig) { u32x2 o; o.x = pk2(acc[blk][4 * ig] * inv, acc[blk][4 * ig + 1] * inv); o.y = pk2(acc[blk][4 * ig + 2] * inv, acc[blk][4 * ig + 3] * inv);
                            *(u32x2*)(orow + 32 * blk + 8 * ig) = o; }
                }
            }
            {
                const float dec = __expf(m0 - c127);
#pragma unroll
                for (int e = 0; e < 16; ++e) Cacc[e] *= dec;
#pragma unroll
                for (int ks = 0; ks < 8; ++ks) {
                    const LAS char* vp = Vimg + (16 * ks + 8 * h + q4) * 272 + 2 * (32 * dvb + 16 * g1) + 8 * p4;
                    const bf16x8 vf = cat8(vtr(vp), vtr(vp + 4 * 272));
                    const LAS char* kp = Kimg + (16 * ks + 8 * h + q4) * 144 + 2 * (32 * db + 16 * g1) + 8 * p4;
                    const s16x4 klo = vtr(kp), khi = vtr(kp + 4 * 144);
                    const LAS float* ep = evec + 16 * ks + 8 * h;
                    float kw[8];
#pragma unroll
                    for (int j = 0; j < 4; ++j) { kw[j] = bf1((unsigned short)klo[j]) * __expf(ep[j] - c127); kw[4 + j] = bf1((unsigned short)khi[j]) * __expf(ep[4 + j] - c127); }
                    u32x4 kk; kk.x = pk2(kw[0], kw[1]); kk.y = pk2(kw[2], kw[3]); kk.z = pk2(kw[4], kw[5]); kk.w = pk2(kw[6], kw[7]);
                    Cacc = MFMA32(vf, __builtin_bit_cast(bf16x8, kk), Cacc);
                }
                const int d = tid & 63; float np_ = 0.f;
#pragma unroll
                for (int s = 0; s < 16; ++s) { const int ss = 16 * w + s; np_ += __expf(evec[ss] - c127) * bf1(*(const LAS unsigned short*)(Kimg + ss * 144 + 2 * d)); }
                npart[w * 64 + d] = np_;
            }
            __syncthreads();
        }
#undef ML_LOAD
#undef ML_BASE
    }
    __syncthreads();
}

DI void mlstm_finish_row(const bf16_t* HF, const bf16_t* HB, const bf16_t* QKV, const float* hnorm, bf16_t* Obuf, int row, int lane) {
    const int c0 = 16 * lane;
    const u32x4 f0 = *(const u32x4*)(HF + (size_t)row * DM + c0), f1 = *(const u32x4*)(HF + (size_t)row * DM + c0 + 8);
    const u32x4 b0 = *(const u32x4*)(HB + (size_t)row * DM + c0), b1 = *(const u32x4*)(HB + (size_t)row * DM + c0 + 8);
    const u32x4 o0 = *(const u32x4*)(QKV + (size_t)row * NIN_A + 2048 + c0), o1 = *(const u32x4*)(QKV + (size_t)row * NIN_A + 2048 + c0 + 8);
    float hs[16], og[16];
#pragma unroll
    for (int k = 0; k < 4; ++k) { hs[2 * k] = bflo(f0[k]) + bflo(b0[k]); hs[2 * k + 1] = bfhi(f0[k]) + bfhi(b0[k]); hs[8 + 2 * k] = bflo(f1[k]) + bflo(b1[k]); hs[8 + 2 * k + 1] = bfhi(f1[k]) + bfhi(b1[k]);
        og[2 * k] = bflo(o0[k]); og[2 * k + 1] = bfhi(o0[k]); og[8 + 2 * k] = bflo(o1[k]); og[8 + 2 * k + 1] = bfhi(o1[k]); }
    float ss = 0.f;
#pragma unroll
    for (int k = 0; k < 16; ++k) ss += hs[k] * hs[k];
    ss += __shfl_xor(ss, 1); ss += __shfl_xor(ss, 2); ss += __shfl_xor(ss, 4);
    const float rstd = 1.f / sqrtf(ss * (1.f / 128.f) + EPS);
    float y[16];
#pragma unroll
    for (int k = 0; k < 16; ++k) y[k] = hs[k] * rstd * hnorm[c0 + k] * (1.f / (1.f + __expf(-og[k])));
    u32x4 w0, w1; w0.x = pk2(y[0], y[1]); w0.y = pk2(y[2], y[3]); w0.z = pk2(y[4], y[5]); w0.w = pk2(y[6], y[7]);
    w1.x = pk2(y[8], y[9]); w1.y = pk2(y[10], y[11]); w1.z = pk2(y[12], y[13]); w1.w = pk2(y[14], y[15]);
    *(u32x4*)(Obuf + (size_t)row * DM + c0) = w0; *(u32x4*)(Obuf + (size_t)row * DM + c0 + 8) = w1;
}
DI void p0_phase(const Params& P, LAS char* lds) {
    int tid_ = threadIdx.x; asm volatile("" : "+v"(tid_)); const int tid = tid_;
    float* mods = (float*)(P.ws + WS_MODS); float* rope = (float*)(P.ws + WS_ROPE); float* hc = (float*)(P.ws + WS_HC);
    const float* c = P.in[1]; const float* cctx = P.in[3]; const float* ada_w = P.in[4]; const float* ada_b = P.in[5];
    { const size_t gt = (size_t)blockIdx.x * NTHREADS + tid, gs = (size_t)gridDim.x * NTHREADS;
      const f32x4* xs = (const f32x4*)P.in[0]; f32x4* xd = (f32x4*)P.out;
      for (size_t i = gt; i < (size_t)MLAT * DM / 4; i += gs) xd[i] = xs[i];
      const f32x4* cs = (const f32x4*)P.in[2]; f32x4* cd = (f32x4*)hc;
      for (size_t i = gt; i < (size_t)MCTX * DM / 4; i += gs) cd[i] = cs[i];
      for (size_t i = gt; i < (size_t)SEQ * 32; i += gs) { const int t = (int)(i >> 5), j = (int)(i & 31);
          const float pos = (float)((j < 16) ? (t >> 6) : (t & 63)); const float inv = powf(10000.0f, -(float)(j & 15) / 16.0f); const float ang = pos * inv;
          rope[2 * i] = cosf(ang); rope[2 * i + 1] = sinf(ang); } }
    LAS float* sc = (LAS float*)lds;
    LAS float* part = sc + 9 * 1024;
    for (int i = tid; i < 9 * 1024; i += NTHREADS) { const int idx = i >> 10, k = i & 1023; const float v = idx < 8 ? c[idx * 1024 + k] : cctx[k]; sc[i] = v / (1.f + expf(-v)); }
    __syncthreads();
    for (int item = blockIdx.x; item < 4 * 48; item += gridDim.x) {
        const int l = item / 48, cb = item % 48, col = tid & 127, kq = tid >> 7;
        const float* W = ada_w + (size_t)l * 1024 * 6144 + cb * 128 + col;
        float acc[9];
#pragma unroll
        for (int i = 0; i < 9; ++i) acc[i] = 0.f;
#pragma unroll 8
        for (int k = kq * 256; k < kq * 256 + 256; ++k) { const float wv = W[(size_t)k * 6144];
#pragma unroll
            for (int i = 0; i < 9; ++i) acc[i] += sc[i * 1024 + k] * wv; }
#pragma unroll
        for (int i = 0; i < 9; ++i) part[(kq * 9 + i) * 128 + col] = acc[i];
        __syncthreads();
        for (int o = tid; o < 9 * 128; o += NTHREADS) { const int i = o >> 7, cc = o & 127;
            const float s = (part[(0 * 9 + i) * 128 + cc] + part[(1 * 9 + i) * 128 + cc]) + (part[(2 * 9 + i) * 128 + cc] + part[(3 * 9 + i) * 128 + cc]) + ada_b[l * 6144 + cb * 128 + cc];
            mods[(size_t)(l * 9 + i) * 6144 + cb * 128 + cc] = s; }
        __syncthreads();
    }
}

__global__ void __launch_bounds__(NTHREADS, 2) mega(Params P) {
    extern __shared__ __attribute__((aligned(16))) unsigned char lds_raw[];
    LAS char* lds = (LAS char*)lds_raw;
    cg::grid_group grid = cg::this_grid();
#define THIN_IDS int tid_ = threadIdx.x; asm volatile("" : "+v"(tid_)); const int lane = tid_ & 63, wave = __builtin_amdgcn_readfirstlane(tid_ >> 6); const int gw = blockIdx.x * 8 + wave, NGW = gridDim.x * 8;
    const int lo = P.ph_lo, hi = P.ph_hi;
    int ph = 0;
#define RUN(k) ((k) >= lo && (k) < hi)
#define SEAM(k) do { if ((k) >= lo && (k) + 1 < hi) { if ((k) == 0) { grid.sync(); bar = xcd_barrier_post((unsigned*)(ws + WS_BARW), (volatile LAS unsigned*)(lds + LDS_BYTES - 64)); } else xcd_barrier(bar); } } while (0)
    unsigned char* ws = P.ws;
    float* mods = (float*)(ws + WS_MODS); const float* rope = (const float*)(ws + WS_ROPE); float* hc = (float*)(ws + WS_HC);
    bf16_t* Win = (bf16_t*)(ws + WS_WIN); bf16_t* Wout = (bf16_t*)(ws + WS_WOUT); bf16_t* W1 = (bf16_t*)(ws + WS_W1); bf16_t* W2 = (bf16_t*)(ws + WS_W2);
    bf16_t* Abuf = (bf16_t*)(ws + WS_ABUF); bf16_t* BIG = (bf16_t*)(ws + WS_BIG); bf16_t* HF = (bf16_t*)(ws + WS_HF); bf16_t* HB = (bf16_t*)(ws + WS_HB);
    float* hlat = P.out; float* PART = (float*)(ws + WS_HF);
    XcdBarrier bar; bar.bar = (unsigned*)(ws + WS_BARW); bar.x = 0; bar.st = (volatile LAS unsigned*)(lds + LDS_BYTES - 64);
    if (threadIdx.x < 16) ((volatile LAS unsigned*)(lds + LDS_BYTES - 64))[threadIdx.x] = 0u;
    if (blockIdx.x == 0 && lo == 0) for (int i = threadIdx.x; i < XCD_BAR_WORDS; i += NTHREADS) ((unsigned*)(ws + WS_BARW))[i] = 0u;
    __syncthreads();

    #ifndef REP_P0
#define REP_P0 1
#endif
#ifndef REP_G24
#define REP_G24 1
#endif
#ifndef REP_N1
#define REP_N1 1
#endif
#ifndef REP_N2
#define REP_N2 1
#endif
#ifndef REP_G1
#define REP_G1 1
#endif
#ifndef REP_G3
#define REP_G3 1
#endif
    if (RUN(ph)) for (int rep = 0; rep < REP_P0; ++rep) { p0_phase(P, lds); __syncthreads(); }
    SEAM(ph); ++ph;
#ifdef EXTRA_SYNCS
    if (hi - lo > 1) for (int q = 0; q < EXTRA_SYNCS; ++q) xcd_barrier(bar);
#endif

#pragma unroll 1
    for (int l = 0; l < DEPTH; ++l) {
        const int kind = l % 3, slot = l / 3;
        const bool need_ctx = l < DEPTH - 1;
        const int Mrows = need_ctx ? MTOT : MLAT;
        const int Nin = kind == 0 ? NIN_A : (kind == 1 ? NIN_B : NIN_C);
        const float* modl = mods + (size_t)l * 9 * 6144;
        if (RUN(ph)) for (int rep = 0; rep < REP_N1; ++rep) {
            THIN_IDS
            LAS float* scr = (LAS float*)(lds + wave * 16384);
            ConvDesc cin, cout, c1, c2;
            if (kind == 0) cin = ConvDesc{P.in[10] + (size_t)slot * 1024 * 3104, Win, 1024, 3104, NIN_A, 0, 512, 1024};
            else if (kind == 1) cin = ConvDesc{P.in[14], Win, 1024, 1536, NIN_B, 1280, 0, 1024};
            else cin = ConvDesc{P.in[17], Win, 1024, 3072, NIN_C, 2048, 0, 1024};
            const float* wo = kind == 0 ? P.in[13] + (size_t)slot * 1024 * 1024 : (kind == 1 ? P.in[16] : P.in[23]);
            cout = ConvDesc{wo, Wout, 1024, 1024, 1024, 0, 0, 0};
            c1 = ConvDesc{P.in[8] + (size_t)l * 1024 * 4096, W1, 1024, 4096, 4096, 0, 0, 0};
            c2 = ConvDesc{P.in[9] + (size_t)l * 4096 * 1024, W2, 4096, 1024, 1024, 0, 0, 0};
            const int n_in = 16 * (Nin / 32), n_out = 16 * 32, n_1 = 16 * 128, n_2 = 64 * 32;
            for (int it = gw; it < n_in + n_out + n_1 + n_2; it += NGW) {
                int rr = it;
                if (rr < n_in) { conv_item(cin, scr, rr, lane); continue; } rr -= n_in;
                if (rr < n_out) { conv_item(cout, scr, rr, lane); continue; } rr -= n_out;
                if (rr < n_1) { conv_item(c1, scr, rr, lane); continue; } rr -= n_1;
                conv_item(c2, scr, rr, lane);
            }
            const float* gn = P.in[6] + l * DM;
            for (int row = gw; row < MTOT; row += NGW) {
                const int idx = row < MLAT ? (row >> 11) : 8;
                float* hrow = row < MLAT ? hlat + (size_t)row * DM : hc + (size_t)(row - MLAT) * DM;
                const bool fold = (row >= MLAT) && (l > 0);
                norm_row(hrow, gn, modl + idx * 6144 + 0 * 1024, modl + idx * 6144 + 1 * 1024, Abuf + (size_t)row * DM, lane,
                         fold ? PART + (size_t)(row - MLAT) * DM : nullptr, 8, (size_t)MCTX * DM, modl - 9 * 6144 + 8 * 6144 + 5 * 1024);
            }
        }
        SEAM(ph); ++ph;
        if (RUN(ph)) for (int rep = 0; rep < REP_G1; ++rep) {
            pg8::Gemm g{Abuf, Win, MTOT, Nin, DM, DM}; pg8::StaticOrder S; S.init(MTOT, Nin, gridDim.x, blockIdx.x);
            EpiQKV E{BIG, Nin, kind == 0 ? 0 : (kind == 1 ? 1280 : 2048), rope};
#ifndef DIS_G1
            pg8::gemm_phase<EpiQKV, pg8::StaticOrder, true, true>((LAS unsigned char*)lds, g, S, E);
#endif
        }
        SEAM(ph); ++ph;
        if (RUN(ph)) {
            if (kind == 0) {
#ifndef DIS_ML
                mlstm_scan(lds, BIG, P.in[11] + slot * 32, HF, HB, need_ctx);
#ifdef DBL_ML
                mlstm_scan(lds, BIG, P.in[11] + slot * 32, HF, HB, need_ctx);
#endif
#endif
            } else if (kind == 1) {
#ifndef DIS_SWA
                swa_phase(lds, BIG, Abuf, P.in[15], need_ctx);
#ifdef DBL_SWA
                swa_phase(lds, BIG, Abuf, P.in[15], need_ctx);
#endif
#endif
            }
            else {
                float s1 = 0.f, s2 = 0.f;
                for (int i = 0; i < 64; ++i) { s1 += P.in[18][i] * P.in[19][i]; s2 += P.in[20][i] * P.in[21][i]; }
                const float lam_init = 0.47071301834358416f;
                const float lam = expf(s1) - expf(s2) + lam_init;
#ifndef DIS_DIFF
                diff_phase(lds, BIG, Abuf, P.in[22], lam, 1.f - lam_init, need_ctx);
#ifdef DBL_DIFF
                diff_phase(lds, BIG, Abuf, P.in[22], lam, 1.f - lam_init, need_ctx);
#endif
#endif
            }
        }
        SEAM(ph); ++ph;
        if (kind == 0) {
            if (RUN(ph)) {
                THIN_IDS
                const float* hn = P.in[12] + slot * 1024;
                for (int row = gw; row < Mrows; row += NGW) mlstm_finish_row(HF, HB, BIG, hn, Abuf, row, lane);
            }
            SEAM(ph);
        }
        ++ph;
        if (RUN(ph)) for (int rep = 0; rep < REP_G24; ++rep) {
            pg8::Gemm g{Abuf, Wout, MLAT, DM, DM, DM}; pg8::StaticOrder S; S.init(MLAT, DM, gridDim.x, blockIdx.x);
            EpiResid E{hlat, hc, modl + 2 * 1024, 1.f / REP_G24};
#ifndef DIS_G2
            pg8::gemm_phase<EpiResid, pg8::StaticOrder, true, true>((LAS unsigned char*)lds, g, S, E);
            if (need_ctx) {
                pg8::Gemm g2{Abuf + (size_t)MLAT * DM, Wout, MCTX, DM, DM / 4, DM}; pg8::SplitOrder S2; S2.init(MCTX, DM, 4, gridDim.x, blockIdx.x);
                EpiPartial E2{PART, MCTX};
                pg8::gemm_phase<EpiPartial, pg8::SplitOrder, true, true>((LAS unsigned char*)lds, g2, S2, E2);
            }
#endif
        }
        SEAM(ph); ++ph;
        if (RUN(ph)) for (int rep = 0; rep < REP_N2; ++rep) {
            THIN_IDS
            const float* gn = P.in[7] + l * DM;
            for (int row = gw; row < Mrows; row += NGW) {
                const int idx = row < MLAT ? (row >> 11) : 8;
                float* hrow = row < MLAT ? hlat + (size_t)row * DM : hc + (size_t)(row - MLAT) * DM;
                const bool fold = (row >= MLAT);
                norm_row(hrow, gn, modl + idx * 6144 + 3 * 1024, modl + idx * 6144 + 4 * 1024, Abuf + (size_t)row * DM, lane,
                         fold ? PART + (size_t)(row - MLAT) * DM : nullptr, 4, (size_t)MCTX * DM, modl + 8 * 6144 + 2 * 1024);
            }
        }
        SEAM(ph); ++ph;
        if (RUN(ph)) for (int rep = 0; rep < REP_G3; ++rep) {
            pg8::Gemm g{Abuf, W1, Mrows, DFF, DM, DM}; pg8::StaticOrder S; S.init(Mrows, DFF, gridDim.x, blockIdx.x);
            EpiSqRelu E{BIG, DFF};
#ifndef DIS_G3
            pg8::gemm_phase<EpiSqRelu, pg8::StaticOrder, true, true>((LAS unsigned char*)lds, g, S, E);
#endif
        }
        SEAM(ph); ++ph;
        if (RUN(ph)) for (int rep = 0; rep < REP_G24; ++rep) {
            pg8::Gemm g{BIG, W2, MLAT, DM, DFF, DFF}; pg8::StaticOrder S; S.init(MLAT, DM, gridDim.x, blockIdx.x);
            EpiResid E{hlat, hc, modl + 5 * 1024, 1.f / REP_G24};
#ifndef DIS_G4
            pg8::gemm_phase<EpiResid, pg8::StaticOrder, true, true>((LAS unsigned char*)lds, g, S, E);
            if (need_ctx) {
                pg8::Gemm g2{BIG + (size_t)MLAT * DFF, W2, MCTX, DM, DFF / 8, DFF}; pg8::SplitOrder S2; S2.init(MCTX, DM, 8, gridDim.x, blockIdx.x);
                EpiPartial E2{PART, MCTX};
                pg8::gemm_phase<EpiPartial, pg8::SplitOrder, true, true>((LAS unsigned char*)lds, g2, S2, E2);
            }
#endif
        }
        SEAM(ph); ++ph;
    }
    if (RUN(ph)) {
        THIN_IDS
        for (int row = gw; row < MLAT; row += NGW) {
            float* hrow = hlat + (size_t)row * DM;
            const f32x4* xr = (const f32x4*)hrow + lane;
            f32x4 v[4]; float s = 0.f;
#pragma unroll
            for (int j = 0; j < 4; ++j) { v[j] = xr[64 * j]; s += (v[j][0] * v[j][0] + v[j][1] * v[j][1]) + (v[j][2] * v[j][2] + v[j][3] * v[j][3]); }
            const float rstd = 1.f / sqrtf(wave_sum(s) * (1.f / DM) + EPS);
#pragma unroll
            for (int j = 0; j < 4; ++j) { const f32x4 gg = ((const f32x4*)P.in[24])[lane + 64 * j]; ((f32x4*)hrow)[lane + 64 * j] = v[j] * rstd * gg; }
        }
    }
#undef RUN
#undef SEAM
}
constexpr int N_PHASES = 1 + 8 * DEPTH + 1;

#ifndef MK_MULTI
#define MK_MULTI 0
#endif
extern "C" void kernel_launch(void* const* d_in, const int* in_sizes, int n_in, void* d_out, int out_size, void* d_ws, size_t ws_size, hipStream_t stream) {
    static int grid = 0;
    if (grid == 0) {
        if (n_in != 25 || ws_size < WS_END) { fprintf(stderr, "kernel_launch: unexpected n_in %d / ws_size %zu\n", n_in, ws_size); grid = -1; return; }
        int dev = 0, cus = 0, per_cu = 0;
        hipGetDevice(&dev); hipDeviceGetAttribute(&cus, hipDeviceAttributeMultiprocessorCount, dev);
        if (hipFuncSetAttribute((const void*)mega, hipFuncAttributeMaxDynamicSharedMemorySize, LDS_BYTES) != hipSuccess) { fprintf(stderr, "hipFuncSetAttribute failed\n"); grid = -1; return; }
        if (hipOccupancyMaxActiveBlocksPerMultiprocessor(&per_cu, (const void*)mega, NTHREADS, LDS_BYTES) != hipSuccess || per_cu < 1) { fprintf(stderr, "occupancy query: %d\n", per_cu); per_cu = 1; }
        (void)hipGetLastError();
        grid = cus * (per_cu > 1 ? 1 : per_cu);
    }
    if (grid < 0) return;
    Params p{};
    for (int i = 0; i < 25; ++i) p.in[i] = (const float*)d_in[i];
    p.out = (float*)d_out; p.ws = (unsigned char*)d_ws;
#if MK_MULTI
    for (int k = 0; k < N_PHASES; ++k) { p.ph_lo = k; p.ph_hi = k + 1; hipLaunchKernelGGL(mega, dim3(grid), dim3(NTHREADS), LDS_BYTES, stream, p); }
#else
    p.ph_lo = 0; p.ph_hi = N_PHASES;
    void* args[] = {&p};
    hipError_t e = hipLaunchCooperativeKernel((const void*)mega, dim3(grid), dim3(NTHREADS), args, LDS_BYTES, stream);
    if (e != hipSuccess) fprintf(stderr, "cooperative launch failed: %s (grid %d)\n", hipGetErrorString(e), grid);
#endif
}
```

Measured before the change: 3.390 ms.

## Rework attention and mLSTM phases: exp2 softmax, lazy rescale, double buffering, XCD mapping

The log2(e) factor is folded into the Q-projection weight scale, so sliding-window and differential attention can use exp2 directly. The online-softmax rescale now runs only when the running max grows by more than a threshold, and the two 32-key tiles are merged into one pass. Differential attention double-buffers K/V in LDS and computes the next block's QK during the current PV step, with barriers staggered across wave groups. Work units are remapped by XCD to improve L2 locality, and the mLSTM scan is split across value halves with precomputed decay vectors. These changes aim to cut exp and rescale arithmetic and to overlap memory with compute, at the cost of more LDS use, more complex synchronisation and some risk to numerical behaviour.

```diff
diff --git a/kernel.hip b/kernel.hip
--- a/kernel.hip
+++ b/kernel.hip
@@ -317,14 +317,14 @@
         u32x2 w; w.x = pk2(y[0], y[1]); w.y = pk2(y[2], y[3]); o8[64 * j] = w;
     }
 }
-struct ConvDesc { const float* W; bf16_t* WT; int K, Nsrc, Ndst, rope_cols, sc_lo, sc_hi; };
+struct ConvDesc { const float* W; bf16_t* WT; int K, Nsrc, Ndst, rope_cols, sc_lo, sc_hi; float sc_val; };
 DI void conv_item(const ConvDesc& d, LAS float* scr, int item, int lane) {
     const int nblk = d.Ndst / 32, kb = item / nblk, nb = item % nblk, k0 = 64 * kb, n0 = 32 * nb;
     const int q = lane & 31, nd = n0 + q;
     int ns = nd;
     if (nd < d.rope_cols) { const int head = nd >> 6, p = nd & 63; ns = head * 64 + (p >> 1) + 32 * (p & 1); }
     const bool valid = ns < d.Nsrc;
-    const float scl = (nd >= d.sc_lo && nd < d.sc_hi) ? 0.125f : 1.f;
+    const float scl = (nd >= d.sc_lo && nd < d.sc_hi) ? d.sc_val : 1.f;
     const float* src = d.W + (size_t)k0 * d.Nsrc + (valid ? ns : 0);
 #pragma unroll 8
     for (int i = 0; i < 32; ++i) { const int kk = 2 * i + (lane >> 5); const float w = src[(size_t)kk * d.Nsrc]; scr[kk * 33 + q] = valid ? w * scl : 0.f; }
@@ -412,7 +412,8 @@
     LAS char* Kimg = lds; LAS char* Vimg = lds + 9216;
     const int srow = tid >> 3, piece = tid & 7;
     const int nunits = 1024 + (need_ctx ? 128 : 0);
-    for (int u = blockIdx.x; u < nunits; u += gridDim.x) {
+    const int vcu = (gridDim.x % 8 == 0) ? (blockIdx.x & 7) * (gridDim.x >> 3) + (blockIdx.x >> 3) : blockIdx.x;
+    for (int u = vcu; u < nunits; u += gridDim.x) {
         int b, kvh, qrow0, t0 = 0, c_lo = 0, n_lat = 0;
         if (u < 1024) { b = u >> 7; kvh = (u >> 5) & 3; t0 = (u & 31) * 64; qrow0 = b * SEQ + t0;
             c_lo = t0 == 0 ? 2 : (t0 == 64 ? 1 : 0); int c_hi = (2176 - t0) / 64; if (c_hi > 5) c_hi = 5; n_lat = c_hi - c_lo; }
@@ -422,7 +423,7 @@
         bf16x8 qf[4];
 #pragma unroll
         for (int s = 0; s < 4; ++s) qf[s] = *(const bf16x8*)(QKV + (size_t)qrow * NIN_B + hq * 64 + 16 * s + 8 * h);
-        float m = sink[hq], l = (h == 0) ? 1.f : 0.f;
+        float m = sink[hq] * 1.4426950408889634f, l = (h == 0) ? 1.f : 0.f;
         f32x16 O[2];
 #pragma unroll
         for (int i = 0; i < 16; ++i) { O[0][i] = 0.f; O[1][i] = 0.f; }
@@ -431,39 +432,42 @@
           const bf16_t* gp = QKV + (size_t)(base + srow) * NIN_B + kvh * 64 + piece * 8; kreg = *(const u32x4*)(gp + 1024); vreg = *(const u32x4*)(gp + 1280); }
         for (int i = 0; i < n; ++i) {
             __syncthreads();
-            *(LAS u32x4*)(Kimg + srow * 144 + piece * 16) = kreg; *(LAS u32x4*)(Vimg + srow * 144 + piece * 16) = vreg;
+            *(LAS u32x4*)(Kimg + srow * 144 + piece * 16) = kreg; *(LAS u32x4*)(Vimg + srow * 192 + piece * 16) = vreg;
             __syncthreads();
             if (i + 1 < n) { const int ii = i + 1; const int base = (ii < n_lat) ? b * SEQ + t0 - 128 + 64 * (c_lo + ii) : MLAT + b * CTX + 64 * (ii - n_lat);
                 const bf16_t* gp = QKV + (size_t)(base + srow) * NIN_B + kvh * 64 + piece * 8; kreg = *(const u32x4*)(gp + 1024); vreg = *(const u32x4*)(gp + 1280); }
             const bool masked = i < n_lat; const int kpos0 = t0 - 128 + 64 * (c_lo + i), qp = t0 + 32 * th + r;
-#pragma unroll
-            for (int tile = 0; tile < 2; ++tile) {
-                f32x16 S;
-#pragma unroll
-                for (int e = 0; e < 16; ++e) S[e] = 0.f;
-#pragma unroll
-                for (int s = 0; s < 4; ++s) { const bf16x8 kf = *(const LAS bf16x8*)(Kimg + (32 * tile + r) * 144 + (16 * s + 8 * h) * 2); S = MFMA32(kf, qf[s], S); }
+            {
+                f32x16 S0, S1;
+#pragma unroll
+                for (int e = 0; e < 16; ++e) { S0[e] = 0.f; S1[e] = 0.f; }
+#pragma unroll
+                for (int s = 0; s < 4; ++s) { const LAS char* kp = Kimg + r * 144 + (16 * s + 8 * h) * 2;
+                    const bf16x8 kf0 = *(const LAS bf16x8*)kp, kf1 = *(const LAS bf16x8*)(kp + 32 * 144); S0 = MFMA32(kf0, qf[s], S0); S1 = MFMA32(kf1, qf[s], S1); }
                 if (masked) {
 #pragma unroll
-                    for (int e = 0; e < 16; ++e) { const int d = kpos0 + 32 * tile + crow(e, h) - qp; if (d > 128 || d < -128) S[e] = -INFINITY; }
+                    for (int e = 0; e < 16; ++e) { const int d = kpos0 + crow(e, h) - qp; if (d > 128 || d < -128) S0[e] = -INFINITY; if (d + 32 > 128 || d + 32 < -128) S1[e] = -INFINITY; }
                 }
-                float tmax = S[0];
-#pragma unroll
-                for (int e = 1; e < 16; ++e) tmax = fmaxf(tmax, S[e]);
+                float tmax = fmaxf(S0[0], S1[0]);
+#pragma unroll
+                for (int e = 1; e < 16; ++e) tmax = fmaxf(tmax, fmaxf(S0[e], S1[e]));
                 tmax = fmaxf(tmax, __shfl_xor(tmax, 32));
-                const float mn = fmaxf(m, tmax), alpha = __expf(m - mn); m = mn;
+                if (__any(tmax > m + 8.f)) {
+                    const float mn = fmaxf(m, tmax), alpha = __builtin_amdgcn_exp2f(m - mn); m = mn; l *= alpha;
+#pragma unroll
+                    for (int e = 0; e < 16; ++e) { O[0][e] *= alpha; O[1][e] *= alpha; }
+                }
                 float ls = 0.f;
 #pragma unroll
-                for (int e = 0; e < 16; ++e) { S[e] = __expf(S[e] - mn); ls += S[e]; }
-                l = l * alpha + ls;
-#pragma unroll
-                for (int e = 0; e < 16; ++e) { O[0][e] *= alpha; O[1][e] *= alpha; }
-                const bf16x8 pf0 = packP<0>(S), pf1 = packP<1>(S);
+                for (int e = 0; e < 16; ++e) { S0[e] = __builtin_amdgcn_exp2f(S0[e] - m); S1[e] = __builtin_amdgcn_exp2f(S1[e] - m); ls += S0[e] + S1[e]; }
+                l += ls;
+                const bf16x8 pa0 = packP<0>(S0), pa1 = packP<1>(S0), pb0 = packP<0>(S1), pb1 = packP<1>(S1);
 #pragma unroll
                 for (int blk = 0; blk < 2; ++blk) {
-                    const LAS char* vp = Vimg + (32 * tile + 4 * h + q4) * 144 + 2 * (32 * blk + 16 * g1) + 8 * p4;
-                    const bf16x8 vf0 = cat8(vtr(vp), vtr(vp + 8 * 144)), vf1 = cat8(vtr(vp + 16 * 144), vtr(vp + 24 * 144));
-                    O[blk] = MFMA32(vf0, pf0, O[blk]); O[blk] = MFMA32(vf1, pf1, O[blk]);
+                    const LAS char* vp = Vimg + (4 * h + q4) * 192 + 2 * (32 * blk + 16 * g1) + 8 * p4;
+                    const bf16x8 vf0 = cat8(vtr(vp), vtr(vp + 8 * 192)), vf1 = cat8(vtr(vp + 16 * 192), vtr(vp + 24 * 192));
+                    const bf16x8 vf2 = cat8(vtr(vp + 32 * 192), vtr(vp + 40 * 192)), vf3 = cat8(vtr(vp + 48 * 192), vtr(vp + 56 * 192));
+                    O[blk] = MFMA32(vf0, pa0, O[blk]); O[blk] = MFMA32(vf1, pa1, O[blk]); O[blk] = MFMA32(vf2, pb0, O[blk]); O[blk] = MFMA32(vf3, pb1, O[blk]);
                 }
             }
         }
@@ -482,16 +486,28 @@
     int tid_ = threadIdx.x; asm volatile("" : "+v"(tid_)); const int tid = tid_, lane = tid & 63, w = __builtin_amdgcn_readfirstlane(tid >> 6), r = lane & 31, h = lane >> 5;
     const int mp = w >> 2, tb = w & 3;
     const int i16 = lane & 15, q4 = i16 >> 2, p4 = i16 & 3, g1 = (lane >> 4) & 1;
-    LAS char* Kimg = lds; LAS char* Vimg = lds + 17408;
-    LAS float* X = (LAS float*)(lds + 34816);
+    constexpr int IMG = 17408, VIMG = 20480;
+    LAS char* Kb = lds; LAS char* Vb = lds + 2 * IMG;
+    LAS float* X = (LAS float*)(lds + 2 * IMG + 2 * VIMG);
     const int srow = tid >> 3, piece = tid & 7;
+    const int wofs = srow * 272 + piece * 16, wofsv = srow * 320 + piece * 16;
     const int nunits = 1024 + (need_ctx ? 128 : 0);
-    for (int u = blockIdx.x; u < nunits; u += gridDim.x) {
+    const int vcu = (gridDim.x % 8 == 0) ? (blockIdx.x & 7) * (gridDim.x >> 3) + (blockIdx.x >> 3) : blockIdx.x;
+    for (int u = vcu; u < nunits; u += gridDim.x) {
         int b, hh, qrow0, n_lat;
         if (u < 1024) { b = u >> 7; hh = (u >> 4) & 7; qrow0 = b * SEQ + (u & 15) * 128; n_lat = 32; }
         else { const int v = u - 1024; b = v >> 4; hh = (v >> 1) & 7; qrow0 = MLAT + b * CTX + (v & 1) * 128; n_lat = 0; }
         const int n = n_lat + 4;
         const int qrow = qrow0 + 32 * tb + r;
+        const bf16_t* gbase = QKV + (size_t)srow * NIN_C + hh * 128 + piece * 8;
+#define DF_ROWS(ii) ((ii) < n_lat ? b * SEQ + 64 * (ii) : MLAT + b * CTX + 64 * ((ii) - n_lat))
+#define DF_LOADK(ii) do { const bf16_t* gp_ = gbase + (size_t)DF_ROWS(ii) * NIN_C; kreg[0] = *(const u32x4*)(gp_ + 1024); kreg[1] = *(const u32x4*)(gp_ + 1024 + 64); } while (0)
+#define DF_LOADV(ii) do { const bf16_t* gp_ = gbase + (size_t)DF_ROWS(ii) * NIN_C; vreg[0] = *(const u32x4*)(gp_ + 2048); vreg[1] = *(const u32x4*)(gp_ + 2048 + 64); } while (0)
+#define DF_WRITEK(buf) do { *(LAS u32x4*)(Kb + (buf) * IMG + wofs) = kreg[0]; *(LAS u32x4*)(Kb + (buf) * IMG + wofs + 128) = kreg[1]; } while (0)
+#define DF_WRITEV(buf) do { *(LAS u32x4*)(Vb + (buf) * VIMG + wofsv) = vreg[0]; *(LAS u32x4*)(Vb + (buf) * VIMG + wofsv + 128) = vreg[1]; } while (0)
+#define DF_QK(Sa, Sb, buf) do { _Pragma("unroll") for (int e = 0; e < 16; ++e) { Sa[e] = 0.f; Sb[e] = 0.f; } \
+            _Pragma("unroll") for (int s = 0; s < 4; ++s) { const LAS char* kp = Kb + (buf) * IMG + r * 272 + mp * 128 + (16 * s + 8 * h) * 2; \
+                const bf16x8 kf0 = *(const LAS bf16x8*)kp, kf1 = *(const LAS bf16x8*)(kp + 32 * 272); Sa = MFMA32(kf0, qf[s], Sa); Sb = MFMA32(kf1, qf[s], Sb); } } while (0)
         bf16x8 qf[4];
 #pragma unroll
         for (int s = 0; s < 4; ++s) qf[s] = *(const bf16x8*)(QKV + (size_t)qrow * NIN_C + (hh * 2 + mp) * 64 + 16 * s + 8 * h);
@@ -502,46 +518,56 @@
 #pragma unroll
             for (int i = 0; i < 16; ++i) O[bk][i] = 0.f;
         u32x4 kreg[2], vreg[2];
-        { const int base = (0 < n_lat) ? b * SEQ : MLAT + b * CTX;
-          const bf16_t* gp = QKV + (size_t)(base + srow) * NIN_C + hh * 128 + piece * 8;
-          kreg[0] = *(const u32x4*)(gp + 1024); kreg[1] = *(const u32x4*)(gp + 1024 + 64); vreg[0] = *(const u32x4*)(gp + 2048); vreg[1] = *(const u32x4*)(gp + 2048 + 64); }
+        f32x16 S0, S1, T0, T1;
+        __syncthreads();
+        DF_LOADK(0); DF_LOADV(0); DF_WRITEK(0); DF_WRITEV(0);
+        DF_LOADK(1); DF_WRITEK(1);
+        DF_LOADK(2); DF_LOADV(1);
+        __syncthreads();
+        DF_QK(S0, S1, 0);
+        __syncthreads();
+        if (w >= 4) __syncthreads();
         for (int i = 0; i < n; ++i) {
+            const int cur = i & 1;
+            if (i + 2 < n) DF_WRITEK(cur);
+            if (i + 3 < n) DF_LOADK(i + 3);
+            if (i + 1 < n) DF_QK(T0, T1, cur ^ 1);
+            float tmax = fmaxf(S0[0], S1[0]);
+#pragma unroll
+            for (int e = 1; e < 16; ++e) tmax = fmaxf(tmax, fmaxf(S0[e], S1[e]));
+            tmax = fmaxf(tmax, __shfl_xor(tmax, 32));
+            if (__any(tmax > m + 8.f)) {
+                const float mn = fmaxf(m, tmax), alpha = __builtin_amdgcn_exp2f(m - mn); m = mn; l *= alpha;
+#pragma unroll
+                for (int bk = 0; bk < 4; ++bk)
+#pragma unroll
+                    for (int e = 0; e < 16; ++e) O[bk][e] *= alpha;
+            }
+            float ls = 0.f;
+#pragma unroll
+            for (int e = 0; e < 16; ++e) { S0[e] = __builtin_amdgcn_exp2f(S0[e] - m); S1[e] = __builtin_amdgcn_exp2f(S1[e] - m); ls += S0[e] + S1[e]; }
+            l += ls;
+            const bf16x8 pa0 = packP<0>(S0), pa1 = packP<1>(S0), pb0 = packP<0>(S1), pb1 = packP<1>(S1);
             __syncthreads();
-            *(LAS u32x4*)(Kimg + srow * 272 + piece * 16) = kreg[0]; *(LAS u32x4*)(Kimg + srow * 272 + 128 + piece * 16) = kreg[1];
-            *(LAS u32x4*)(Vimg + srow * 272 + piece * 16) = vreg[0]; *(LAS u32x4*)(Vimg + srow * 272 + 128 + piece * 16) = vreg[1];
+            if (i + 1 < n) DF_WRITEV(cur ^ 1);
+            if (i + 2 < n) DF_LOADV(i + 2);
+#pragma unroll
+            for (int blk = 0; blk < 4; ++blk) {
+                const LAS char* vp = Vb + cur * VIMG + (4 * h + q4) * 320 + 2 * (32 * blk + 16 * g1) + 8 * p4;
+                const bf16x8 vf0 = cat8(vtr(vp), vtr(vp + 8 * 320)), vf1 = cat8(vtr(vp + 16 * 320), vtr(vp + 24 * 320));
+                const bf16x8 vf2 = cat8(vtr(vp + 32 * 320), vtr(vp + 40 * 320)), vf3 = cat8(vtr(vp + 48 * 320), vtr(vp + 56 * 320));
+                O[blk] = MFMA32(vf0, pa0, O[blk]); O[blk] = MFMA32(vf1, pa1, O[blk]); O[blk] = MFMA32(vf2, pb0, O[blk]); O[blk] = MFMA32(vf3, pb1, O[blk]);
+            }
+            S0 = T0; S1 = T1;
             __syncthreads();
-            if (i + 1 < n) { const int ii = i + 1; const int base = (ii < n_lat) ? b * SEQ + 64 * ii : MLAT + b * CTX + 64 * (ii - n_lat);
-                const bf16_t* gp = QKV + (size_t)(base + srow) * NIN_C + hh * 128 + piece * 8;
-                kreg[0] = *(const u32x4*)(gp + 1024); kreg[1] = *(const u32x4*)(gp + 1024 + 64); vreg[0] = *(const u32x4*)(gp + 2048); vreg[1] = *(const u32x4*)(gp + 2048 + 64); }
-#pragma unroll
-            for (int tile = 0; tile < 2; ++tile) {
-                f32x16 S;
-#pragma unroll
-                for (int e = 0; e < 16; ++e) S[e] = 0.f;
-#pragma unroll
-                for (int s = 0; s < 4; ++s) { const bf16x8 kf = *(const LAS bf16x8*)(Kimg + (32 * tile + r) * 272 + mp * 128 + (16 * s + 8 * h) * 2); S = MFMA32(kf, qf[s], S); }
-                float tmax = S[0];
-#pragma unroll
-                for (int e = 1; e < 16; ++e) tmax = fmaxf(tmax, S[e]);
-                tmax = fmaxf(tmax, __shfl_xor(tmax, 32));
-                const float mn = fmaxf(m, tmax), alpha = __expf(m - mn); m = mn;
-                float ls = 0.f;
-#pragma unroll
-                for (int e = 0; e < 16; ++e) { S[e] = __expf(S[e] - mn); ls += S[e]; }
-                l = l * alpha + ls;
-#pragma unroll
-                for (int bk = 0; bk < 4; ++bk)
-#pragma unroll
-                    for (int e = 0; e < 16; ++e) O[bk][e] *= alpha;
-                const bf16x8 pf0 = packP<0>(S), pf1 = packP<1>(S);
-#pragma unroll
-                for (int blk = 0; blk < 4; ++blk) {
-                    const LAS char* vp = Vimg + (32 * tile + 4 * h + q4) * 272 + 2 * (32 * blk + 16 * g1) + 8 * p4;
-                    const bf16x8 vf0 = cat8(vtr(vp), vtr(vp + 8 * 272)), vf1 = cat8(vtr(vp + 16 * 272), vtr(vp + 24 * 272));
-                    O[blk] = MFMA32(vf0, pf0, O[blk]); O[blk] = MFMA32(vf1, pf1, O[blk]);
-                }
-            }
-        }
+        }
+        if (w < 4) __syncthreads();
+#undef DF_ROWS
+#undef DF_LOADK
+#undef DF_LOADV
+#undef DF_WRITEK
+#undef DF_WRITEV
+#undef DF_QK
         const float inv = 1.f / (l + __shfl_xor(l, 32));
         if (mp == 1) {
 #pragma unroll
@@ -571,95 +597,107 @@
 }
 DI void mlstm_scan(LAS char* lds, const bf16_t* QKV, const float* gate_b, bf16_t* HF, bf16_t* HB, bool need_ctx) {
     int tid_ = threadIdx.x; asm volatile("" : "+v"(tid_)); const int tid = tid_, lane = tid & 63, w = __builtin_amdgcn_readfirstlane(tid >> 6), r = lane & 31, h = lane >> 5;
-    const int tb = w & 3, dvh = w >> 2, dvb = w & 3, db = w >> 2;
+    const int dvq = w >> 2, tb = (w < 4) ? w : 7 - w;
+    const bool st_wave = tb <= 1; const int dvb = dvq, db = tb;
     const int i16 = lane & 15, q4 = i16 >> 2, p4 = i16 & 3, g1 = (lane >> 4) & 1;
     LAS char* Qimg = lds;
     LAS char* Kimg = lds + 18432;
     LAS char* Vimg = lds + 36864;
-    LAS char* Cimg = lds + 71680;
-    LAS float* bvec = (LAS float*)(lds + 89088);
-    LAS float* evec = bvec + 128;
-    LAS float* cvec = bvec + 256;
-    LAS float* n0 = bvec + 384;
-    LAS float* npart = bvec + 448;
-    LAS float* scal = bvec + 960;
-    for (int it = blockIdx.x; it < 128; it += gridDim.x) {
-        const int b = it >> 4, hh = (it >> 1) & 7, dir = it & 1;
+    LAS char* Cimg = lds + 61440;
+    LAS float* bv = (LAS float*)(lds + 73728);
+    LAS float* ev = bv + 18 * 128;
+    LAS float* Mv = ev + 18 * 128;
+    LAS float* n0 = Mv + 18 * 128;
+    LAS float* npart = n0 + 64;
+    LAS float* M127 = npart + 512;
+    LAS float* blast = M127 + 32;
+    for (int it = blockIdx.x; it < 256; it += gridDim.x) {
+        const int b = it >> 5, hh = (it >> 2) & 7, dir = (it >> 1) & 1, dvh = it & 1;
         const float gb_i = gate_b[(2 * dir) * 8 + hh], gb_f = gate_b[(2 * dir + 1) * 8 + hh];
         bf16_t* HO = dir ? HB : HF;
         f32x16 Cacc;
 #pragma unroll
         for (int e = 0; e < 16; ++e) Cacc[e] = 0.f;
         const int srow = tid >> 2, pc = tid & 3;
-        u32x4 qreg[2], kreg[2], vreg[4]; float raw_i = 0.f, raw_f = 0.f;
+        u32x4 qreg[2], kreg[2], vreg[2];
 #define ML_BASE(ci) ((ci) < 2 ? MLAT + b * CTX + 128 * (dir ? 1 - (ci) : (ci)) : b * SEQ + 128 * (dir ? 15 - ((ci) - 2) : ((ci) - 2)))
 #define ML_LOAD(ci) do { const int base_ = ML_BASE(ci); const int grow_ = dir ? base_ + 127 - srow : base_ + srow; \
             const bf16_t* gp_ = QKV + (size_t)grow_ * NIN_A + hh * 64 + pc * 8; \
             qreg[0] = *(const u32x4*)(gp_); qreg[1] = *(const u32x4*)(gp_ + 32); kreg[0] = *(const u32x4*)(gp_ + 512); kreg[1] = *(const u32x4*)(gp_ + 512 + 32); \
-            const bf16_t* gv_ = QKV + (size_t)grow_ * NIN_A + 1024 + hh * 128 + pc * 8; \
-            vreg[0] = *(const u32x4*)(gv_); vreg[1] = *(const u32x4*)(gv_ + 32); vreg[2] = *(const u32x4*)(gv_ + 64); vreg[3] = *(const u32x4*)(gv_ + 96); \
-            if (tid < 128) { const int gr2_ = dir ? base_ + 127 - tid : base_ + tid; const bf16_t* gg_ = QKV + (size_t)gr2_ * NIN_A + 3072 + (2 * dir) * 8 + hh; raw_i = bf1(gg_[0]); raw_f = bf1(gg_[8]); } } while (0)
+            const bf16_t* gv_ = QKV + (size_t)grow_ * NIN_A + 1024 + hh * 128 + dvh * 64 + pc * 8; \
+            vreg[0] = *(const u32x4*)(gv_); vreg[1] = *(const u32x4*)(gv_ + 32); } while (0)
         ML_LOAD(0);
         __syncthreads();
+        for (int idx = tid; idx < 18 * 128; idx += NTHREADS) {
+            const int ci = idx >> 7, tp = idx & 127; const int base = ML_BASE(ci); const int grow = dir ? base + 127 - tp : base + tp;
+            const bf16_t* gg = QKV + (size_t)grow * NIN_A + 3072 + (2 * dir) * 8 + hh;
+            const float xi = bf1(gg[0]) + gb_i, xf = bf1(gg[8]) + gb_f;
+            ev[idx] = xi; bv[idx] = fminf(xf, 0.f) - __logf(1.f + __expf(-fabsf(xf)));
+        }
+        __syncthreads();
+        for (int ci = w; ci < 18; ci += 8) {
+            LAS float* bc = bv + ci * 128; LAS float* ec = ev + ci * 128; LAS float* mc = Mv + ci * 128;
+            const float lf0 = bc[2 * lane], lf1 = bc[2 * lane + 1], li0 = ec[2 * lane], li1 = ec[2 * lane + 1];
+            const float s2 = lf0 + lf1; float inc = s2;
+#pragma unroll
+            for (int o = 1; o < 64; o <<= 1) { const float v = __shfl_up(inc, o); if (lane >= o) inc += v; }
+            const float b0 = inc - s2 + lf0, b1 = inc;
+            const float e0 = li0 - b0, e1 = li1 - b1;
+            float mx = fmaxf(e0, e1);
+#pragma unroll
+            for (int o = 1; o < 64; o <<= 1) { const float v = __shfl_up(mx, o); if (lane >= o) mx = fmaxf(mx, v); }
+            float ex = __shfl_up(mx, 1); if (lane == 0) ex = -INFINITY;
+            bc[2 * lane] = b0; bc[2 * lane + 1] = b1; ec[2 * lane] = e0; ec[2 * lane + 1] = e1;
+            mc[2 * lane] = fmaxf(ex, e0); mc[2 * lane + 1] = mx;
+            if (lane == 63) { M127[ci] = mx; blast[ci] = b1; }
+        }
+        if (tid < 64) n0[tid] = 0.f;
+        __syncthreads();
+        float m0 = 0.f, dec_prev = 0.f;
         for (int ci = 0; ci < 18; ++ci) {
-            *(LAS u32x4*)(Qimg + srow * 144 + pc * 16) = qreg[0]; *(LAS u32x4*)(Qimg + srow * 144 + 64 + pc * 16) = qreg[1];
-            *(LAS u32x4*)(Kimg + srow * 144 + pc * 16) = kreg[0]; *(LAS u32x4*)(Kimg + srow * 144 + 64 + pc * 16) = kreg[1];
-#pragma unroll
-            for (int k = 0; k < 4; ++k) *(LAS u32x4*)(Vimg + srow * 272 + 64 * k + pc * 16) = vreg[k];
-            if (tid < 128) { const float xf = raw_f + gb_f; evec[tid] = raw_i + gb_i; bvec[tid] = fminf(xf, 0.f) - log1pf(__expf(-fabsf(xf))); }
-#pragma unroll
-            for (int ig = 0; ig < 4; ++ig) { u32x2 o; o.x = pk2(Cacc[4 * ig], Cacc[4 * ig + 1]); o.y = pk2(Cacc[4 * ig + 2], Cacc[4 * ig + 3]);
-                *(LAS u32x2*)(Cimg + (32 * db + r) * 272 + 2 * (32 * dvb + 8 * ig + 4 * h)) = o; }
-            if (tid < 64) { float nn = 0.f; if (ci > 0) { const float dec = __expf(scal[0] - scal[1]); nn = dec * n0[tid];
-#pragma unroll
-                    for (int p = 0; p < 8; ++p) nn += npart[p * 64 + tid]; }
-                n0[tid] = nn; }
-            __syncthreads();
-            if (w == 0) {
-                const float m0 = (ci > 0) ? scal[2] + scal[1] : 0.f;
-                const float lf0 = bvec[2 * lane], lf1 = bvec[2 * lane + 1], li0 = evec[2 * lane], li1 = evec[2 * lane + 1];
-                const float s2 = lf0 + lf1; float inc = s2;
-#pragma unroll
-                for (int o = 1; o < 64; o <<= 1) { const float v = __shfl_up(inc, o); if (lane >= o) inc += v; }
-                const float b0 = inc - s2 + lf0, b1 = inc;
-                const float e0 = li0 - b0, e1 = li1 - b1;
-                float mx = fmaxf(e0, e1);
-#pragma unroll
-                for (int o = 1; o < 64; o <<= 1) { const float v = __shfl_up(mx, o); if (lane >= o) mx = fmaxf(mx, v); }
-                float ex = __shfl_up(mx, 1); if (lane == 0) ex = -INFINITY;
-                const float M0 = fmaxf(ex, e0), M1 = mx;
-                LDS_WAIT();
-                bvec[2 * lane] = b0; bvec[2 * lane + 1] = b1; evec[2 * lane] = e0; evec[2 * lane + 1] = e1;
-                cvec[2 * lane] = fmaxf(M0, m0); cvec[2 * lane + 1] = fmaxf(M1, m0);
-                if (lane == 63) { scal[0] = m0; scal[1] = fmaxf(M1, m0); scal[2] = b1; }
+            const float c127 = fmaxf(M127[ci], m0), dec = __expf(m0 - c127);
+            {
+                const float us = __expf(ev[ci * 128 + srow] - c127);
+                *(LAS u32x4*)(Qimg + srow * 144 + pc * 16) = qreg[0]; *(LAS u32x4*)(Qimg + srow * 144 + 64 + pc * 16) = qreg[1];
+#pragma unroll
+                for (int k = 0; k < 2; ++k) { u32x4 o;
+#pragma unroll
+                    for (int e = 0; e < 4; ++e) o[e] = pk2(bflo(kreg[k][e]) * us, bfhi(kreg[k][e]) * us);
+                    *(LAS u32x4*)(Kimg + srow * 144 + 64 * k + pc * 16) = o; }
+                *(LAS u32x4*)(Vimg + srow * 192 + pc * 16) = vreg[0]; *(LAS u32x4*)(Vimg + srow * 192 + 64 + pc * 16) = vreg[1];
+                if (st_wave) {
+#pragma unroll
+                    for (int ig = 0; ig < 4; ++ig) { u32x2 o; o.x = pk2(Cacc[4 * ig], Cacc[4 * ig + 1]); o.y = pk2(Cacc[4 * ig + 2], Cacc[4 * ig + 3]);
+                        *(LAS u32x2*)(Cimg + (32 * db + r) * 192 + 2 * (32 * dvb + 8 * ig + 4 * h)) = o; }
+                }
+                if (tid < 64 && ci > 0) { float nn = dec_prev * n0[tid];
+#pragma unroll
+                    for (int p = 0; p < 8; ++p) nn += npart[p * 64 + tid];
+                    n0[tid] = nn; }
             }
             __syncthreads();
             if (ci + 1 < 18) ML_LOAD(ci + 1);
-            const float m0 = scal[0], c127 = scal[1];
             {
                 const int t = 32 * tb + r;
-                const float c_t = cvec[t], b_t = bvec[t], cw = __expf(m0 - c_t);
+                const float c_t = fmaxf(Mv[ci * 128 + t], m0), b_t = bv[ci * 128 + t], r_t = __expf(c127 - c_t);
                 bf16x8 qf[4];
 #pragma unroll
                 for (int ks = 0; ks < 4; ++ks) qf[ks] = *(const LAS bf16x8*)(Qimg + t * 144 + (16 * ks + 8 * h) * 2);
-                f32x16 acc[2];
-#pragma unroll
-                for (int e = 0; e < 16; ++e) { acc[0][e] = 0.f; acc[1][e] = 0.f; }
+                f32x16 acc;
+#pragma unroll
+                for (int e = 0; e < 16; ++e) acc[e] = 0.f;
                 float dn = 0.f;
 #pragma unroll
                 for (int ks = 0; ks < 4; ++ks) {
-#pragma unroll
-                    for (int blk = 0; blk < 2; ++blk) {
-                        const LAS char* cp = Cimg + (16 * ks + 8 * h + q4) * 272 + 2 * (64 * dvh + 32 * blk + 16 * g1) + 8 * p4;
-                        const bf16x8 cf = cat8(vtr(cp), vtr(cp + 4 * 272));
-                        acc[blk] = MFMA32(cf, qf[ks], acc[blk]);
-                    }
+                    const LAS char* cp = Cimg + (16 * ks + 8 * h + q4) * 192 + 2 * (32 * dvq + 16 * g1) + 8 * p4;
+                    const bf16x8 cf = cat8(vtr(cp), vtr(cp + 4 * 192));
+                    acc = MFMA32(cf, qf[ks], acc);
                     const u32x4 qu = __builtin_bit_cast(u32x4, qf[ks]); const LAS float* np = n0 + 16 * ks + 8 * h;
                     dn += bflo(qu.x) * np[0] + bfhi(qu.x) * np[1] + bflo(qu.y) * np[2] + bfhi(qu.y) * np[3] + bflo(qu.z) * np[4] + bfhi(qu.z) * np[5] + bflo(qu.w) * np[6] + bfhi(qu.w) * np[7];
                 }
                 dn += __shfl_xor(dn, 32);
 #pragma unroll
-                for (int e = 0; e < 16; ++e) { acc[0][e] *= cw; acc[1][e] *= cw; }
+                for (int e = 0; e < 16; ++e) acc[e] *= dec;
                 float dsum = 0.f;
                 for (int st = 0; st <= tb; ++st) {
                     f32x16 S;
@@ -667,51 +705,47 @@
                     for (int e = 0; e < 16; ++e) S[e] = 0.f;
 #pragma unroll
                     for (int ks = 0; ks < 4; ++ks) { const bf16x8 kf = *(const LAS bf16x8*)(Kimg + (32 * st + r) * 144 + (16 * ks + 8 * h) * 2); S = MFMA32(kf, qf[ks], S); }
-#pragma unroll
-                    for (int e = 0; e < 16; ++e) { const int s = 32 * st + crow(e, h); const float wgt = (s <= t) ? __expf(evec[s] - c_t) : 0.f; S[e] *= wgt; dsum += S[e]; }
+                    if (st == tb) {
+#pragma unroll
+                        for (int e = 0; e < 16; ++e) if (crow(e, h) > r) S[e] = 0.f;
+                    }
+#pragma unroll
+                    for (int e = 0; e < 16; ++e) dsum += S[e];
                     const bf16x8 pf0 = packP<0>(S), pf1 = packP<1>(S);
-#pragma unroll
-                    for (int blk = 0; blk < 2; ++blk) {
-                        const LAS char* vp = Vimg + (32 * st + 4 * h + q4) * 272 + 2 * (64 * dvh + 32 * blk + 16 * g1) + 8 * p4;
-                        const bf16x8 vf0 = cat8(vtr(vp), vtr(vp + 8 * 272)), vf1 = cat8(vtr(vp + 16 * 272), vtr(vp + 24 * 272));
-                        acc[blk] = MFMA32(vf0, pf0, acc[blk]); acc[blk] = MFMA32(vf1, pf1, acc[blk]);
-                    }
+                    const LAS char* vp = Vimg + (32 * st + 4 * h + q4) * 192 + 2 * (32 * dvq + 16 * g1) + 8 * p4;
+                    const bf16x8 vf0 = cat8(vtr(vp), vtr(vp + 8 * 192)), vf1 = cat8(vtr(vp + 16 * 192), vtr(vp + 24 * 192));
+                    acc = MFMA32(vf0, pf0, acc); acc = MFMA32(vf1, pf1, acc);
                 }
                 dsum += __shfl_xor(dsum, 32);
-                const float den = dsum + cw * dn;
-                const float inv = 1.f / fmaxf(fabsf(den), __expf(-(b_t + c_t)));
+                const float den = r_t * (dsum + dec * dn);
+                const float inv = r_t / fmaxf(fabsf(den), __expf(-(b_t + c_t)));
                 if (ci >= 2 || need_ctx) {
                     const int base = ML_BASE(ci); const int orow_i = dir ? base + 127 - t : base + t;
-                    bf16_t* orow = HO + (size_t)orow_i * DM + hh * 128 + 64 * dvh + 4 * h;
-#pragma unroll
-                    for (int blk = 0; blk < 2; ++blk)
-#pragma unroll
-                        for (int ig = 0; ig < 4; ++ig) { u32x2 o; o.x = pk2(acc[blk][4 * ig] * inv, acc[blk][4 * ig + 1] * inv); o.y = pk2(acc[blk][4 * ig + 2] * inv, acc[blk][4 * ig + 3] * inv);
-                            *(u32x2*)(orow + 32 * blk + 8 * ig) = o; }
+                    bf16_t* orow = HO + (size_t)orow_i * DM + hh * 128 + dvh * 64 + 32 * dvq + 4 * h;
+#pragma unroll
+                    for (int ig = 0; ig < 4; ++ig) { u32x2 o; o.x = pk2(acc[4 * ig] * inv, acc[4 * ig + 1] * inv); o.y = pk2(acc[4 * ig + 2] * inv, acc[4 * ig + 3] * inv);
+                        *(u32x2*)(orow + 8 * ig) = o; }
                 }
             }
+            if (st_wave) {
+#pragma unroll
+                for (int e = 0; e < 16; ++e) Cacc[e] *= dec;
+#pragma unroll
+                for (int ks = 0; ks < 8; ++ks) {
+                    const LAS char* vp = Vimg + (16 * ks + 8 * h + q4) * 192 + 2 * (32 * dvb + 16 * g1) + 8 * p4;
+                    const bf16x8 vf = cat8(vtr(vp), vtr(vp + 4 * 192));
+                    const LAS char* kp = Kimg + (16 * ks + 8 * h + q4) * 144 + 2 * (32 * db + 16 * g1) + 8 * p4;
+                    const bf16x8 kf = cat8(vtr(kp), vtr(kp + 4 * 144));
+                    Cacc = MFMA32(vf, kf, Cacc);
+                }
+            }
             {
-                const float dec = __expf(m0 - c127);
-#pragma unroll
-                for (int e = 0; e < 16; ++e) Cacc[e] *= dec;
-#pragma unroll
-                for (int ks = 0; ks < 8; ++ks) {
-                    const LAS char* vp = Vimg + (16 * ks + 8 * h + q4) * 272 + 2 * (32 * dvb + 16 * g1) + 8 * p4;
-                    const bf16x8 vf = cat8(vtr(vp), vtr(vp + 4 * 272));
-                    const LAS char* kp = Kimg + (16 * ks + 8 * h + q4) * 144 + 2 * (32 * db + 16 * g1) + 8 * p4;
-                    const s16x4 klo = vtr(kp), khi = vtr(kp + 4 * 144);
-                    const LAS float* ep = evec + 16 * ks + 8 * h;
-                    float kw[8];
-#pragma unroll
-                    for (int j = 0; j < 4; ++j) { kw[j] = bf1((unsigned short)klo[j]) * __expf(ep[j] - c127); kw[4 + j] = bf1((unsigned short)khi[j]) * __expf(ep[4 + j] - c127); }
-                    u32x4 kk; kk.x = pk2(kw[0], kw[1]); kk.y = pk2(kw[2], kw[3]); kk.z = pk2(kw[4], kw[5]); kk.w = pk2(kw[6], kw[7]);
-                    Cacc = MFMA32(vf, __builtin_bit_cast(bf16x8, kk), Cacc);
-                }
                 const int d = tid & 63; float np_ = 0.f;
 #pragma unroll
-                for (int s = 0; s < 16; ++s) { const int ss = 16 * w + s; np_ += __expf(evec[ss] - c127) * bf1(*(const LAS unsigned short*)(Kimg + ss * 144 + 2 * d)); }
+                for (int s = 0; s < 16; ++s) np_ += bf1(*(const LAS unsigned short*)(Kimg + (16 * w + s) * 144 + 2 * d));
                 npart[w * 64 + d] = np_;
             }
+            dec_prev = dec; m0 = blast[ci] + c127;
             __syncthreads();
         }
 #undef ML_LOAD
@@ -831,13 +865,13 @@
             THIN_IDS
             LAS float* scr = (LAS float*)(lds + wave * 16384);
             ConvDesc cin, cout, c1, c2;
-            if (kind == 0) cin = ConvDesc{P.in[10] + (size_t)slot * 1024 * 3104, Win, 1024, 3104, NIN_A, 0, 512, 1024};
-            else if (kind == 1) cin = ConvDesc{P.in[14], Win, 1024, 1536, NIN_B, 1280, 0, 1024};
-            else cin = ConvDesc{P.in[17], Win, 1024, 3072, NIN_C, 2048, 0, 1024};
+            if (kind == 0) cin = ConvDesc{P.in[10] + (size_t)slot * 1024 * 3104, Win, 1024, 3104, NIN_A, 0, 512, 1024, 0.125f};
+            else if (kind == 1) cin = ConvDesc{P.in[14], Win, 1024, 1536, NIN_B, 1280, 0, 1024, 0.125f * 1.4426950408889634f};
+            else cin = ConvDesc{P.in[17], Win, 1024, 3072, NIN_C, 2048, 0, 1024, 0.125f * 1.4426950408889634f};
             const float* wo = kind == 0 ? P.in[13] + (size_t)slot * 1024 * 1024 : (kind == 1 ? P.in[16] : P.in[23]);
-            cout = ConvDesc{wo, Wout, 1024, 1024, 1024, 0, 0, 0};
-            c1 = ConvDesc{P.in[8] + (size_t)l * 1024 * 4096, W1, 1024, 4096, 4096, 0, 0, 0};
-            c2 = ConvDesc{P.in[9] + (size_t)l * 4096 * 1024, W2, 4096, 1024, 1024, 0, 0, 0};
+            cout = ConvDesc{wo, Wout, 1024, 1024, 1024, 0, 0, 0, 1.f};
+            c1 = ConvDesc{P.in[8] + (size_t)l * 1024 * 4096, W1, 1024, 4096, 4096, 0, 0, 0, 1.f};
+            c2 = ConvDesc{P.in[9] + (size_t)l * 4096 * 1024, W2, 4096, 1024, 1024, 0, 0, 0, 1.f};
             const int n_in = 16 * (Nin / 32), n_out = 16 * 32, n_1 = 16 * 128, n_2 = 64 * 32;
             for (int it = gw; it < n_in + n_out + n_1 + n_2; it += NGW) {
                 int rr = it;
```

After: 3.107 ms. 1.09x faster.
